# Performance work log

Hardware: AMD Instinct MI355X
Metric: run time of the kernel (lower is better)

Reference implementation:

```python
"""Bidirectional hybrid encoder trunk: DEPTH layers, each a single sandwich-normalised mixer sub-layer with two parallel token mixers.

Per layer:
  h = RMSNorm_pre(x)
  one combined input projection h @ W_in, whose columns are split into
    - mixer A (LongNet-style dilated sliding-window softmax attention, bidirectional, centred):
      3 head groups x 4 heads x 128 dims with (window, dilation) = (128,1), (512,4), (2048,16);
      partial rotary (theta 5e5) on the first 32 of 128 head dims; each query attends to
      offsets {-64d..64d step d} (keys gathered by stride via residue classes + banded blocks);
      the 3 group outputs are combined per head/position weighted by their softmax denominators
      (softmax over the groups' log-sum-exp values); then times SiLU(z_A) (width 512)
    - mixer B (GLA: gated linear attention, chunked, low-rank data-dependent decay), 4 heads,
      key dim 128 / value dim 256 per head; one forward scan (inclusive) + one backward scan
      (strictly future) with separate low-rank gate parameters, summed; per-head RMSNorm;
      times SiLU(z_B) (width 1024)
    - per-channel merge-gate logits (2 x D_MODEL) and the rank-16 gate down-projections of GLA
  each branch projected to D_MODEL, merged as sigmoid(g_A)*y_A + sigmoid(g_B)*y_B,
  one output projection, RMSNorm_post, residual add.
Input x: (BATCH, SEQ, D_MODEL) float32. Output: (BATCH, SEQ, D_MODEL).
"""
import jax, jax.numpy as jnp
from jax import lax
import numpy as np

D_MODEL = 1024
BATCH = 8
SEQ = 4096
DEPTH = 2

A_GROUPS = ((128, 1), (512, 4), (2048, 16))
A_HEADS = 4
A_HEAD_DIM = 128
A_WIDTH = A_HEADS * A_HEAD_DIM
ROPE_THETA = 500000.0
ROPE_DIM = A_HEAD_DIM // 4

B_HEADS = 4
B_KEY_DIM = D_MODEL // 2 // B_HEADS
B_VAL_DIM = D_MODEL // B_HEADS
B_KEY_WIDTH = B_HEADS * B_KEY_DIM
B_VAL_WIDTH = B_HEADS * B_VAL_DIM
GATE_RANK = 16
GATE_NORMALIZER = 16.0
GLA_CHUNK = 64

N_BRANCHES = 2
NORM_EPS = 1e-6
NEG_BIG = -1e30

IN_WIDTHS = (
    3 * len(A_GROUPS) * A_WIDTH,
    A_WIDTH,
    B_KEY_WIDTH,
    B_KEY_WIDTH,
    B_VAL_WIDTH,
    B_VAL_WIDTH,
    N_BRANCHES * D_MODEL,
    GATE_RANK,
    GATE_RANK,
)
IN_DIM = sum(IN_WIDTHS)


def rmsnorm(x, w):
    xf = x.astype(jnp.float32)
    y = xf * lax.rsqrt(jnp.mean(xf * xf, axis=-1, keepdims=True) + NORM_EPS)
    return (y * w.astype(jnp.float32)).astype(x.dtype)


def rope_partial(x, pos):
    inv_freq = ROPE_THETA ** (-jnp.arange(0, ROPE_DIM, 2, dtype=jnp.float32) / ROPE_DIM)
    ang = pos.astype(jnp.float32)[:, None] * inv_freq[None, :]
    cos = jnp.cos(ang)[None, :, None, :]
    sin = jnp.sin(ang)[None, :, None, :]
    xr = x[..., :ROPE_DIM].astype(jnp.float32)
    x1, x2 = jnp.split(xr, 2, axis=-1)
    rot = jnp.concatenate([x1 * cos - x2 * sin, x2 * cos + x1 * sin], axis=-1)
    return jnp.concatenate([rot.astype(x.dtype), x[..., ROPE_DIM:]], axis=-1)


def dilated_window_attention(q, k, v, dilation, half_span):
    """Each query i attends to keys i + dilation*m, |m| <= half_span, inside the sequence.
    q, k, v: (B, S, H, Dh). Returns output (B, S, H, Dh) and log-sum-exp (B, S, H) float32.
    Positions are split into `dilation` residue classes (contiguous stride gather); within a class
    the pattern is a band of half-width half_span, swept with banded blocks of size half_span."""
    B, S, H, Dh = q.shape
    L = S // dilation
    blk = half_span
    nb = -(-L // blk)
    Lp = nb * blk

    def to_classes(t):
        return t.reshape(B, L, dilation, H, Dh).transpose(0, 2, 3, 1, 4)

    qc = jnp.pad(to_classes(q), ((0, 0), (0, 0), (0, 0), (0, Lp - L), (0, 0)))
    qc = qc.reshape(B, dilation, H, nb, blk, Dh)

    def key_windows(t):
        tc = jnp.pad(to_classes(t), ((0, 0), (0, 0), (0, 0), (blk, Lp - L + blk), (0, 0)))
        tc = tc.reshape(B, dilation, H, nb + 2, blk, Dh)
        return jnp.concatenate([tc[:, :, :, :-2], tc[:, :, :, 1:-1], tc[:, :, :, 2:]], axis=4)

    kw = key_windows(k)
    vw = key_windows(v)

    s = jnp.einsum('bghnqe,bghnke->bghnqk', qc, kw).astype(jnp.float32) * (Dh ** -0.5)
    n_idx = jnp.arange(nb)[:, None, None]
    tq = n_idx * blk + jnp.arange(blk)[None, :, None]
    tk = (n_idx - 1) * blk + jnp.arange(3 * blk)[None, None, :]
    valid = (jnp.abs(tk - tq) <= half_span) & (tk >= 0) & (tk < L)
    s = jnp.where(valid, s, jnp.float32(NEG_BIG))
    lse = jax.nn.logsumexp(s, axis=-1)
    p = jnp.exp(s - lse[..., None])
    o = jnp.einsum('bghnqk,bghnke->bghnqe', p.astype(v.dtype), vw)

    o = o.reshape(B, dilation, H, Lp, Dh)[:, :, :, :L].transpose(0, 3, 1, 2, 4).reshape(B, S, H, Dh)
    lse = lse.reshape(B, dilation, H, Lp)[:, :, :, :L].transpose(0, 3, 1, 2).reshape(B, S, H)
    return o, lse


def gla_chunked(q, k, v, log_g, strict):
    """Gated linear attention, chunked form (float32).
    q, k, log_g: (B, H, S, dk); v: (B, H, S, dv). State S_t = diag(g_t) S_{t-1} + k_t^T v_t.
    strict=False: o_t = q_t S_t ; strict=True: o_t = q_t S_{t-1}."""
    B, H, S, dk = q.shape
    dv = v.shape[-1]
    C = GLA_CHUNK
    n = S // C
    q = q.reshape(B, H, n, C, dk)
    k = k.reshape(B, H, n, C, dk)
    v = v.reshape(B, H, n, C, dv)
    b = jnp.cumsum(log_g.reshape(B, H, n, C, dk), axis=3)
    q_dec = q * jnp.exp(b)
    k_inv = k * jnp.exp(-b)
    a = jnp.einsum('bhncd,bhnjd->bhncj', q_dec, k_inv)
    mask = jnp.tril(jnp.ones((C, C), dtype=bool), k=-1 if strict else 0)
    o_intra = jnp.einsum('bhncj,bhnje->bhnce', jnp.where(mask, a, 0.0), v)

    b_last = b[:, :, :, -1:, :]
    k_end = k * jnp.exp(b_last - b)
    chunk_decay = jnp.exp(b_last[:, :, :, 0, :])

    def step(state, xs):
        qd, ke, vv, dec = xs
        o = jnp.einsum('bhcd,bhde->bhce', qd, state)
        state = dec[..., None] * state + jnp.einsum('bhcd,bhce->bhde', ke, vv)
        return state, o

    xs = (jnp.moveaxis(q_dec, 2, 0), jnp.moveaxis(k_end, 2, 0),
          jnp.moveaxis(v, 2, 0), jnp.moveaxis(chunk_decay, 2, 0))
    _, o_inter = lax.scan(step, jnp.zeros((B, H, dk, dv), jnp.float32), xs)
    o = o_intra + jnp.moveaxis(o_inter, 0, 2)
    return o.reshape(B, H, S, dv)


def gla_gate(lr, w_up, b_up):
    logits = (jnp.einsum('bsr,rk->bsk', lr, w_up) + b_up).astype(jnp.float32)
    g = jax.nn.log_sigmoid(logits) / GATE_NORMALIZER
    Bsz, S, _ = g.shape
    return g.reshape(Bsz, S, B_HEADS, B_KEY_DIM).transpose(0, 2, 1, 3)


def hybrid_layer(x, pos, norm_pre, w_in, gate_up_fwd, gate_bias_fwd, gate_up_bwd, gate_bias_bwd,
                 gla_out_norm, w_branch_a, w_branch_b, w_out, norm_post):
    Bsz, S, _ = x.shape
    h = rmsnorm(x, norm_pre)
    proj = jnp.einsum('bsd,de->bse', h, w_in)
    splits = [int(c) for c in np.cumsum(IN_WIDTHS)[:-1]]
    a_qkv, z_a, qb, kb, vb, z_b, merge_logits, lr_f, lr_b = jnp.split(proj, splits, axis=-1)

    outs, lses = [], []
    a_qkv = a_qkv.reshape(Bsz, S, len(A_GROUPS), 3, A_HEADS, A_HEAD_DIM)
    for gi, (window, dilation) in enumerate(A_GROUPS):
        qg = rope_partial(a_qkv[:, :, gi, 0], pos)
        kg = rope_partial(a_qkv[:, :, gi, 1], pos)
        vg = a_qkv[:, :, gi, 2]
        o_g, lse_g = dilated_window_attention(qg, kg, vg, dilation, window // (2 * dilation))
        outs.append(o_g)
        lses.append(lse_g)
    w_groups = jax.nn.softmax(jnp.stack(lses, axis=0), axis=0)
    o_a = jnp.sum(w_groups[..., None] * jnp.stack(outs, axis=0).astype(jnp.float32), axis=0)
    y_a = o_a.reshape(Bsz, S, A_WIDTH).astype(x.dtype) * jax.nn.silu(z_a)

    def heads(t, d):
        return t.reshape(Bsz, S, B_HEADS, d).transpose(0, 2, 1, 3).astype(jnp.float32)
    q_gla = heads(qb, B_KEY_DIM) * (B_KEY_DIM ** -0.5)
    k_gla = heads(kb, B_KEY_DIM)
    v_gla = heads(vb, B_VAL_DIM)
    g_f = gla_gate(lr_f, gate_up_fwd, gate_bias_fwd)
    g_b = gla_gate(lr_b, gate_up_bwd, gate_bias_bwd)
    o_f = gla_chunked(q_gla, k_gla, v_gla, g_f, strict=False)
    flip = lambda t: jnp.flip(t, axis=2)
    o_bw = flip(gla_chunked(flip(q_gla), flip(k_gla), flip(v_gla), flip(g_b), strict=True))
    o_b = o_f + o_bw
    o_b = o_b * lax.rsqrt(jnp.mean(o_b * o_b, axis=-1, keepdims=True) + NORM_EPS) * gla_out_norm.astype(jnp.float32)
    y_b = o_b.transpose(0, 2, 1, 3).reshape(Bsz, S, B_VAL_WIDTH).astype(x.dtype) * jax.nn.silu(z_b)

    gate_a, gate_b = jnp.split(jax.nn.sigmoid(merge_logits), N_BRANCHES, axis=-1)
    merged = (gate_a * jnp.einsum('bse,ed->bsd', y_a, w_branch_a)
              + gate_b * jnp.einsum('bse,ed->bsd', y_b, w_branch_b))
    out = jnp.einsum('bsd,de->bse', merged, w_out)
    return x + rmsnorm(out, norm_post)


def setup_inputs(seed: int = 0) -> dict:
    key = jax.random.key(seed)
    ks = jax.random.split(key, 13)
    f32 = jnp.float32
    nrm = lambda k, shape, scale: jax.random.normal(k, shape, f32) * scale
    return {
        "x": nrm(ks[0], (BATCH, SEQ, D_MODEL), 1.0),
        "norm_pre": 1.0 + nrm(ks[1], (DEPTH, D_MODEL), 0.02),
        "w_in": nrm(ks[2], (DEPTH, D_MODEL, IN_DIM), D_MODEL ** -0.5),
        "gate_up_fwd": nrm(ks[3], (DEPTH, GATE_RANK, B_KEY_WIDTH), GATE_RANK ** -0.5),
        "gate_bias_fwd": nrm(ks[4], (DEPTH, B_KEY_WIDTH), 0.02),
        "gate_up_bwd": nrm(ks[5], (DEPTH, GATE_RANK, B_KEY_WIDTH), GATE_RANK ** -0.5),
        "gate_bias_bwd": nrm(ks[6], (DEPTH, B_KEY_WIDTH), 0.02),
        "gla_out_norm": 1.0 + nrm(ks[7], (DEPTH, B_VAL_DIM), 0.02),
        "w_branch_a": nrm(ks[8], (DEPTH, A_WIDTH, D_MODEL), A_WIDTH ** -0.5),
        "w_branch_b": nrm(ks[9], (DEPTH, B_VAL_WIDTH, D_MODEL), B_VAL_WIDTH ** -0.5),
        "w_out": nrm(ks[10], (DEPTH, D_MODEL, D_MODEL), D_MODEL ** -0.5),
        "norm_post": 1.0 + nrm(ks[11], (DEPTH, D_MODEL), 0.02),
    }


def reference(x, norm_pre, w_in, gate_up_fwd, gate_bias_fwd, gate_up_bwd, gate_bias_bwd,
              gla_out_norm, w_branch_a, w_branch_b, w_out, norm_post):
    pos = jnp.arange(x.shape[1], dtype=jnp.int32)
    for l in range(DEPTH):
        x = hybrid_layer(x, pos, norm_pre[l], w_in[l], gate_up_fwd[l], gate_bias_fwd[l],
                         gate_up_bwd[l], gate_bias_bwd[l], gla_out_norm[l], w_branch_a[l],
                         w_branch_b[l], w_out[l], norm_post[l])
    return x
```

## Files before the change

kernel.hip:

```cpp
#include <hip/hip_runtime.h>
#include <cstdio>
#include <cstdint>
__device__ __forceinline__ int fresh_lane() { int l; asm volatile("v_mbcnt_lo_u32_b32 %0, -1, 0\n\tv_mbcnt_hi_u32_b32 %0, -1, %0" : "=v"(l)); return l; }
namespace pg8 {
#define PG8_LAS __attribute__((address_space(3)))
typedef unsigned short bf16_t;
typedef short bf16x8 __attribute__((ext_vector_type(8)));
typedef float f32x4 __attribute__((ext_vector_type(4)));
typedef unsigned u32x4 __attribute__((ext_vector_type(4)));
constexpr int BM = 256, BK = 64, HALF = 128, HTB = HALF * BK * 2  , STAGE_BYTES = 8 * HTB, NXCD = 8, WGM = 8;

__host__ __device__ __forceinline__ int lds_byte(int r, int c) { const int st = (r >> 4) * 2 + (c >> 5), rr = r & 15, cc = c & 31, ob = rr * 64 + cc * 2; return st * 1024 + (ob ^ (((ob >> 9) & 1) << 5)); }
__host__ __device__ __forceinline__ void stage_rc(int b, int& R, int& C) { const int st = b / 1024, sb = b % 1024, swz = sb ^ (((sb >> 9) & 1) << 5); R = (st >> 1) * 16 + swz / 64; C = (st & 1) * 32 + (swz % 64) / 2; }
__host__ __device__ __forceinline__ int perm32(int rho) { const int n = rho >> 4, i = rho & 15; return 8 * (i >> 2) + 4 * n + (i & 3); }

struct Unit { int pm, pn; };
struct Gemm { const bf16_t* A; const bf16_t* Bt; int M, N, K; };

struct StaticOrder {
    int nM, nN, nwg, G, c;
    __host__ __device__ void init(int M, int N, int G_, int c_) { nM = M / BM; nN = N / BM; nwg = nM * nN; G = G_; c = c_; }
    __host__ __device__ bool next(int i, Unit& u) const {
        const long L = (long)i * G + c; if (L >= nwg) return false;
        int wgid = (int)L; { const int q = nwg / NXCD, r = nwg % NXCD, xcd = wgid % NXCD, off = wgid / NXCD; wgid = (xcd < r ? xcd * (q + 1) : r * (q + 1) + (xcd - r) * q) + off; }
        const int nig = WGM * nN, gid = wgid / nig, fm = gid * WGM, gsz = (nM - fm) < WGM ? (nM - fm) : WGM;
        u.pm = fm + ((wgid % nig) % gsz); u.pn = (wgid % nig) / gsz; return true;
    }
    __device__ __forceinline__ void a_ready(const Unit&) const {}
    __device__ __forceinline__ void done(const Unit&) const {}
};


__device__ __forceinline__ unsigned cvt_pk_bf16(float lo, float hi) { unsigned r; asm volatile("v_cvt_pk_bf16_f32 %0, %1, %2" : "=v"(r) : "v"(lo), "v"(hi)); return r; }
template <class Epi, class Sched, bool ALIGN_EPI = false, bool SP2 = false>
__device__ __forceinline__ void gemm_phase(PG8_LAS unsigned char* lds, const Gemm g, const Sched& S, const Epi& E, int wave_id) {
    const int lane = fresh_lane(), wid = wave_id, tid = wid * 64 + lane, wr = wid >> 2, wc = wid & 3, fr = lane & 15, fq = lane >> 4;
    const int K = g.K, nt = K / BK;
    unsigned voffA[2], voffB[2];
#pragma unroll
    for (int i = 0; i < 2; ++i) { int R, C; stage_rc(tid * 16 + i * 8192, R, C); const int Rb = Epi::PERM ? ((R & ~31) + perm32(R & 31)) : R;
        voffA[i] = (unsigned)(R * K + C) * 2u; voffB[i] = (unsigned)(Rb * K + C) * 2u; }
    const size_t kstep = (size_t)(BK * 2);
    const size_t hstep = (size_t)HALF * K * 2;
    const size_t tstep = 2 * hstep;
    const unsigned ldsw = (unsigned)wid * 1024u;
    const int aoff = lds_byte(wr * 64 + fr, fq * 8), boff = lds_byte(wc * 32 + fr, fq * 8);
#define PG8_SA(b, h) (((b) * 2 + (h)) * HTB)
#define PG8_SB(b, h) ((4 + (b) * 2 + (h)) * HTB)
#define PG8_STAGE(bufoff, gbase, voff) do { _Pragma("unroll") for (int _i = 0; _i < 2; ++_i) \
        __builtin_amdgcn_global_load_lds((const unsigned*)((const char*)(gbase) + (voff)[_i]), (PG8_LAS unsigned*)(lds + (bufoff) + ldsw + _i * 8192), 16, 0, 0); } while (0)
#define PG8_LDA(dst, b, h) do { _Pragma("unroll") for (int m = 0; m < 4; ++m) _Pragma("unroll") for (int k = 0; k < 2; ++k) dst[m][k] = *(const PG8_LAS bf16x8*)(lds + PG8_SA(b, h) + aoff + m * 2048 + k * 1024); } while (0)
#define PG8_LDB(dst, b, h) do { _Pragma("unroll") for (int n = 0; n < 2; ++n) _Pragma("unroll") for (int k = 0; k < 2; ++k) dst[n][k] = *(const PG8_LAS bf16x8*)(lds + PG8_SB(b, h) + boff + n * 2048 + k * 1024); } while (0)
#define PG8_MMA(ai, bj, At, Bt) do { __builtin_amdgcn_s_setprio(1); _Pragma("unroll") for (int m = 0; m < 4; ++m) _Pragma("unroll") for (int n = 0; n < 2; ++n) _Pragma("unroll") for (int k = 0; k < 2; ++k) \
        acc[ai][bj][m][n] = __builtin_amdgcn_mfma_f32_16x16x32_bf16(Bt[n][k], At[m][k], acc[ai][bj][m][n], 0, 0, 0); __builtin_amdgcn_s_setprio(0); } while (0)
#define PG8_WAIT_V(n) asm volatile("s_waitcnt vmcnt(" #n ")" ::: "memory")
#define PG8_WAIT_L(n) asm volatile("s_waitcnt lgkmcnt(" #n ")" ::: "memory")
#define PG8_BAR __builtin_amdgcn_s_barrier()
#define PG8_SCHED __builtin_amdgcn_sched_barrier(0)
    Unit cur, nxt; int ui = 0;
    if (!S.next(0, cur)) return;
    f32x4 acc[2][2][4][2];
#pragma unroll
    for (int a = 0; a < 2; ++a)
#pragma unroll
        for (int b = 0; b < 2; ++b)
#pragma unroll
            for (int m = 0; m < 4; ++m)
#pragma unroll
                for (int n = 0; n < 2; ++n) acc[a][b][m][n] = (f32x4){0.f, 0.f, 0.f, 0.f};
    bf16x8 At[4][2], B0[2][2], B1[2][2];
    const char* cA = (const char*)g.A + (size_t)cur.pm * tstep; const char* cB = (const char*)g.Bt + (size_t)cur.pn * tstep;
    S.a_ready(cur);
    if constexpr (SP2) {
        PG8_STAGE(PG8_SB(0, 0), cB, voffB); PG8_STAGE(PG8_SB(0, 1), cB + hstep, voffB); PG8_STAGE(PG8_SA(0, 0), cA, voffA); PG8_STAGE(PG8_SA(0, 1), cA + hstep, voffA);
        if (wr == 1) PG8_BAR;
        PG8_WAIT_V(2); PG8_BAR;
        PG8_STAGE(PG8_SB(1, 0), cB + kstep, voffB); PG8_STAGE(PG8_SA(1, 0), cA + kstep, voffA); PG8_STAGE(PG8_SB(1, 1), cB + hstep + kstep, voffB);
        PG8_WAIT_V(6); PG8_BAR;
    } else {
        PG8_STAGE(PG8_SB(0, 0), cB, voffB); PG8_STAGE(PG8_SA(0, 0), cA, voffA); PG8_STAGE(PG8_SB(0, 1), cB + hstep, voffB); PG8_STAGE(PG8_SA(0, 1), cA + hstep, voffA);
        if (wr == 1) PG8_BAR;
        PG8_WAIT_V(4); PG8_BAR;
        PG8_STAGE(PG8_SB(1, 0), cB + kstep, voffB); PG8_STAGE(PG8_SA(1, 0), cA + kstep, voffA); PG8_STAGE(PG8_SB(1, 1), cB + hstep + kstep, voffB);
        PG8_WAIT_V(6); PG8_BAR;
    }
    for (;;) {
        const bool has_next = S.next(ui + 1, nxt);
        const char* nA = has_next ? (const char*)g.A + (size_t)nxt.pm * tstep : cA; const char* nB = has_next ? (const char*)g.Bt + (size_t)nxt.pn * tstep : cB;
        for (int t = 0; t < nt; t += 2) {
            if constexpr (Epi::MIDT > 0) { if (t == Epi::MIDT) E.mid(acc, cur, wr, wc, fr, fq); }
            const bool last = (t == nt - 2);
            const char* a1 = cA + (size_t)(t + 1) * kstep;
            const char* a2 = last ? nA : cA + (size_t)(t + 2) * kstep; const char* b2 = last ? nB : cB + (size_t)(t + 2) * kstep;
            const char* a3 = a2 + kstep; const char* b3 = b2 + kstep;
            if (last && has_next) S.a_ready(nxt);
            if constexpr (SP2) {
            PG8_LDB(B0, 0, 0); PG8_LDB(B1, 0, 1); PG8_SCHED; PG8_LDA(At, 0, 0); PG8_STAGE(PG8_SA(1, 1), a1 + hstep, voffA);
            PG8_WAIT_V(8); PG8_WAIT_L(0); PG8_BAR; PG8_MMA(0, 0, At, B0); PG8_MMA(0, 1, At, B1); PG8_BAR; PG8_SCHED;
            PG8_LDA(At, 0, 1); PG8_STAGE(PG8_SB(0, 0), b2, voffB); PG8_STAGE(PG8_SB(0, 1), b2 + hstep, voffB); PG8_STAGE(PG8_SA(0, 0), a2, voffA);
            PG8_WAIT_V(8); PG8_WAIT_L(0); PG8_BAR; PG8_MMA(1, 0, At, B0); PG8_MMA(1, 1, At, B1); PG8_BAR; PG8_SCHED;
            PG8_LDB(B0, 1, 0); PG8_LDB(B1, 1, 1); PG8_SCHED; PG8_LDA(At, 1, 0); PG8_STAGE(PG8_SA(0, 1), a2 + hstep, voffA);
            PG8_WAIT_V(8); PG8_WAIT_L(0); PG8_BAR; PG8_MMA(0, 0, At, B0); PG8_MMA(0, 1, At, B1); PG8_BAR; PG8_SCHED;
            PG8_LDA(At, 1, 1); PG8_STAGE(PG8_SB(1, 0), b3, voffB); PG8_STAGE(PG8_SB(1, 1), b3 + hstep, voffB); PG8_STAGE(PG8_SA(1, 0), a3, voffA);
            PG8_WAIT_V(8); PG8_WAIT_L(0); PG8_BAR; PG8_MMA(1, 0, At, B0); PG8_MMA(1, 1, At, B1); PG8_BAR; PG8_SCHED;
            } else {
            PG8_LDB(B0, 0, 0); PG8_SCHED; PG8_LDA(At, 0, 0); PG8_STAGE(PG8_SA(1, 1), a1 + hstep, voffA);
            PG8_WAIT_L(8); PG8_BAR; PG8_WAIT_L(0); PG8_MMA(0, 0, At, B0); PG8_BAR; PG8_SCHED;
            PG8_LDB(B1, 0, 1); PG8_STAGE(PG8_SB(0, 0), b2, voffB);
            PG8_BAR; PG8_WAIT_L(0); PG8_MMA(0, 1, At, B1); PG8_BAR;
            PG8_LDA(At, 0, 1); PG8_STAGE(PG8_SA(0, 0), a2, voffA);
            PG8_BAR; PG8_WAIT_L(0); PG8_MMA(1, 0, At, B0); PG8_BAR; PG8_SCHED;
            PG8_STAGE(PG8_SB(0, 1), b2 + hstep, voffB);
            PG8_WAIT_V(6); PG8_BAR; PG8_MMA(1, 1, At, B1); PG8_BAR;
            PG8_LDB(B0, 1, 0); PG8_SCHED; PG8_LDA(At, 1, 0); PG8_STAGE(PG8_SA(0, 1), a2 + hstep, voffA);
            PG8_WAIT_L(8); PG8_BAR; PG8_WAIT_L(0); PG8_MMA(0, 0, At, B0); PG8_BAR; PG8_SCHED;
            PG8_LDB(B1, 1, 1); PG8_STAGE(PG8_SB(1, 0), b3, voffB);
            PG8_BAR; PG8_WAIT_L(0); PG8_MMA(0, 1, At, B1); PG8_BAR;
            PG8_LDA(At, 1, 1); PG8_STAGE(PG8_SA(1, 0), a3, voffA);
            PG8_BAR; PG8_WAIT_L(0); PG8_MMA(1, 0, At, B0); PG8_BAR; PG8_SCHED;
            PG8_STAGE(PG8_SB(1, 1), b3 + hstep, voffB);
            PG8_WAIT_V(6); PG8_BAR; PG8_MMA(1, 1, At, B1); PG8_BAR;
            }
        }
        if constexpr (ALIGN_EPI) { if (wr == 0) PG8_BAR; }
        if constexpr (!Epi::AFTER_DRAIN) { E(acc, cur, wr, wc, fr, fq); S.done(cur); }
        if (!has_next) break;
#pragma unroll
        for (int a = 0; a < 2; ++a)
#pragma unroll
            for (int b = 0; b < 2; ++b)
#pragma unroll
                for (int m = 0; m < 4; ++m)
#pragma unroll
                    for (int n = 0; n < 2; ++n) acc[a][b][m][n] = (f32x4){0.f, 0.f, 0.f, 0.f};
        cur = nxt; cA = nA; cB = nB; ++ui;
        if constexpr (ALIGN_EPI) { if (wr == 1) PG8_BAR; }
    }
    PG8_WAIT_V(0);
    if constexpr (!ALIGN_EPI) { if (wr == 0) PG8_BAR; }
    PG8_BAR;
    if constexpr (Epi::AFTER_DRAIN) { E.fused(acc, cur, wr, wc, fr, fq, lds, wid, lane); S.done(cur); }
#undef PG8_SA
#undef PG8_SB
#undef PG8_STAGE
#undef PG8_LDA
#undef PG8_LDB
#undef PG8_MMA
#undef PG8_WAIT_V
#undef PG8_WAIT_L
#undef PG8_BAR
#undef PG8_SCHED
}
}

#define LAS __attribute__((address_space(3)))
typedef unsigned short bf16_t;
typedef short bf16x8 __attribute__((ext_vector_type(8)));
typedef short s16x4 __attribute__((ext_vector_type(4)));
typedef float f32x4 __attribute__((ext_vector_type(4)));
typedef float f32x2 __attribute__((ext_vector_type(2)));
typedef unsigned u32x4 __attribute__((ext_vector_type(4)));
typedef unsigned u32x2 __attribute__((ext_vector_type(2)));

constexpr int NWAVES = 8, NTHR = 512;
constexpr int T = 32768, DM = 1024, SEQ = 4096, NB = 8;
constexpr int IN_DIM = 10272;
constexpr int NWIN_TILES = 41, NWIN = NWIN_TILES * 256;
constexpr float NORM_EPS = 1e-6f;
constexpr float QSCALE = 0.08838834764831845f;

constexpr size_t MiB = 1u << 20;
constexpr size_t WS_CTL = 0;
constexpr size_t WS_WIN = 1 * MiB;
constexpr size_t WIN_BYTES = (size_t)NWIN * 1024 * 2;
constexpr size_t WS_WA = 42 * MiB;
constexpr size_t WS_WB = 44 * MiB;
constexpr size_t WS_WO = 48 * MiB;
constexpr size_t WS_ROPEC = 52 * MiB, WS_ROPES = WS_ROPEC + 256 * 1024;
constexpr size_t WS_LSE = 53 * MiB;
constexpr size_t WS_LR = 55 * MiB;
constexpr size_t WS_ROWSS = 59 * MiB;
constexpr size_t WS_H = 62 * MiB;
constexpr size_t WS_X = 126 * MiB;
constexpr size_t X_QO = WS_X + 0 * MiB, X_KA = WS_X + 96 * MiB, X_VA = WS_X + 192 * MiB, X_ZA = WS_X + 288 * MiB;
constexpr size_t X_GQ = WS_X + 96 * MiB, X_GK = WS_X + 128 * MiB, X_GVL = WS_X + 160 * MiB, X_GVH = WS_X + 352 * MiB, X_BF = WS_X + 0 * MiB, X_BB = WS_X + 32 * MiB;
constexpr size_t X_OF = WS_X + 192 * MiB, X_OB = WS_X + 288 * MiB;
constexpr int OF_LD = 1536, OF_C0 = 512;
constexpr size_t X_ZB = WS_X + 0 * MiB, X_GA = WS_X + 64 * MiB, X_GB = WS_X + 128 * MiB, X_OUT = WS_X + 0 * MiB;
constexpr size_t WS_END = WS_X + 384 * MiB;

constexpr int LDS_BYTES = 147456;

__device__ __forceinline__ float bf2f(unsigned v) { return __uint_as_float(v << 16); }
__device__ __forceinline__ float bflo(unsigned w) { return __uint_as_float(w << 16); }
__device__ __forceinline__ float bfhi(unsigned w) { return __uint_as_float(w & 0xffff0000u); }
typedef __bf16 bf16x2_t __attribute__((ext_vector_type(2)));
__device__ __forceinline__ unsigned pk2(float lo, float hi) { f32x2 v = {lo, hi}; bf16x2_t b = __builtin_convertvector(v, bf16x2_t); return __builtin_bit_cast(unsigned, b); }
template <int M> __device__ __forceinline__ float xsum(float v) {
    if constexpr (M < 32) return v + __builtin_bit_cast(float, __builtin_amdgcn_ds_swizzle(__builtin_bit_cast(int, v), (M << 10) | 0x1F));
    else { const unsigned u = __builtin_bit_cast(unsigned, v); auto r = __builtin_amdgcn_permlane32_swap(u, u, false, false); return __builtin_bit_cast(float, r[0]) + __builtin_bit_cast(float, r[1]); }
}
template <int M> __device__ __forceinline__ float xmax(float v) {
    if constexpr (M < 32) return fmaxf(v, __builtin_bit_cast(float, __builtin_amdgcn_ds_swizzle(__builtin_bit_cast(int, v), (M << 10) | 0x1F)));
    else { const unsigned u = __builtin_bit_cast(unsigned, v); auto r = __builtin_amdgcn_permlane32_swap(u, u, false, false); return fmaxf(__builtin_bit_cast(float, r[0]), __builtin_bit_cast(float, r[1])); }
}
__device__ __forceinline__ float wave_sum(float v) { v += __shfl_xor(v, 1); v += __shfl_xor(v, 2); v += __shfl_xor(v, 4); v += __shfl_xor(v, 8); v += __shfl_xor(v, 16); v += __shfl_xor(v, 32); return v; }
__device__ __forceinline__ float sigmoidf_(float x) { return __builtin_amdgcn_rcpf(1.0f + __builtin_amdgcn_exp2f(-1.4426950408889634f * x)); }

struct EpiProj {
    static constexpr bool PERM = true, AFTER_DRAIN = false; static constexpr int MIDT = 0;
    int tau0; unsigned char* ws; const float* ropec; const float* ropes;
    __device__ __forceinline__ void operator()(const f32x4 (&acc)[2][2][4][2], const pg8::Unit& u, int wr, int wc, int fr, int fq) const {
        const int tau = tau0 + u.pn;
        int mode = 0, ldc = 512, colt = 0, dsh = 0; bf16_t* base = nullptr;
        if (tau < 18) { const int g = tau / 6, t = (tau % 6) >> 1, half = tau & 1; colt = half * 256; dsh = 2 * g;
                        base = (bf16_t*)(ws + (t == 0 ? X_QO : (t == 1 ? X_KA : X_VA)) + (size_t)g * 32 * MiB); mode = t < 2 ? 3 : 0; }
        else if (tau < 20) { base = (bf16_t*)(ws + X_ZA); colt = (tau - 18) * 256; mode = 1; }
        else if (tau < 22) { base = (bf16_t*)(ws + X_GQ); colt = (tau - 20) * 256; }
        else if (tau < 24) { base = (bf16_t*)(ws + X_GK); colt = (tau - 22) * 256; }
        else if (tau < 28) { base = (bf16_t*)(ws + (tau < 26 ? X_GVL : X_GVH)); colt = ((tau - 24) & 1) * 256; }
        else if (tau == 28) { mode = 4; }
        else if (tau < 33) { base = (bf16_t*)(ws + X_ZB); ldc = 1024; colt = (tau - 29) * 256; mode = 1; }
        else if (tau < 37) { base = (bf16_t*)(ws + X_GA); ldc = 1024; colt = (tau - 33) * 256; mode = 2; }
        else { base = (bf16_t*)(ws + X_GB); ldc = 1024; colt = (tau - 37) * 256; mode = 2; }
        const int row0 = u.pm * 256 + wr * 64 + fr;
        if (mode == 4) {
            if (wc == 0) { float* LR = (float*)(ws + WS_LR);
#pragma unroll
                for (int ai = 0; ai < 2; ++ai)
#pragma unroll
                    for (int m = 0; m < 4; ++m) { float* rp = LR + (size_t)(row0 + ai * 128 + m * 16) * 32 + 8 * fq;
                        *(f32x4*)(rp) = acc[ai][0][m][0]; *(f32x4*)(rp + 4) = acc[ai][0][m][1]; } }
            return;
        }
        const int col0 = colt + wc * 32 + 8 * fq;
#pragma unroll
        for (int ai = 0; ai < 2; ++ai) {
            f32x4 csv[4], snv[4];
            if (mode == 3 && wc == 0) {
#pragma unroll
                for (int m = 0; m < 4; ++m) { const int pos = (row0 + ai * 128 + m * 16) & (SEQ - 1); csv[m] = *(const f32x4*)(ropec + pos * 16 + 4 * fq); snv[m] = *(const f32x4*)(ropes + pos * 16 + 4 * fq); } }
#pragma unroll
            for (int m = 0; m < 4; ++m) { const int row = row0 + ai * 128 + m * 16;
                const int srow = (row & ~(SEQ - 1)) | (((row & ((1 << dsh) - 1)) << (12 - dsh)) | ((row & (SEQ - 1)) >> dsh));
                bf16_t* rowp = base + (size_t)srow * ldc + col0;
                const f32x4 cs = csv[m], sn = snv[m];
#pragma unroll
                for (int bj = 0; bj < 2; ++bj) { f32x4 v0 = acc[ai][bj][m][0], v1 = acc[ai][bj][m][1];
                    if (mode == 1) {
#pragma unroll
                        for (int j = 0; j < 4; ++j) { v0[j] = v0[j] * sigmoidf_(v0[j]); v1[j] = v1[j] * sigmoidf_(v1[j]); } }
                    else if (mode == 2) {
#pragma unroll
                        for (int j = 0; j < 4; ++j) { v0[j] = sigmoidf_(v0[j]); v1[j] = sigmoidf_(v1[j]); } }
                    else if (mode == 3 && wc == 0) {
                        f32x4 a = v0, b = v1;
                        v0[0] = a[0] * cs[0] - a[1] * sn[0]; v0[1] = a[1] * cs[0] + a[0] * sn[0]; v0[2] = a[2] * cs[1] - a[3] * sn[1]; v0[3] = a[3] * cs[1] + a[2] * sn[1];
                        v1[0] = b[0] * cs[2] - b[1] * sn[2]; v1[1] = b[1] * cs[2] + b[0] * sn[2]; v1[2] = b[2] * cs[3] - b[3] * sn[3]; v1[3] = b[3] * cs[3] + b[2] * sn[3]; }
                    u32x4 w; w.x = pk2(v0[0], v0[1]); w.y = pk2(v0[2], v0[3]); w.z = pk2(v1[0], v1[1]); w.w = pk2(v1[2], v1[3]);
                    *(u32x4*)(rowp + bj * 128) = w; } } }
    }
};
struct EpiMerge {
    static constexpr bool PERM = true, AFTER_DRAIN = false; static constexpr int MIDT = 8;
    const bf16_t* GA; const bf16_t* GB; bf16_t* O;
    __device__ __forceinline__ void mid(f32x4 (&acc)[2][2][4][2], const pg8::Unit& u, int wr, int wc, int fr, int fq) const {
        int row0 = u.pm * 256 + wr * 64 + fr; const int col0 = u.pn * 256 + wc * 32 + 8 * fq;
#pragma unroll
        for (int ai = 0; ai < 2; ++ai)
#pragma unroll
            for (int mh = 0; mh < 2; ++mh) {
                asm volatile("" : "+v"(row0));
                u32x4 ga[2][2], gb[2][2];
#pragma unroll
                for (int m2 = 0; m2 < 2; ++m2) { const size_t off = (size_t)(row0 + ai * 128 + (2 * mh + m2) * 16) * 1024 + col0;
#pragma unroll
                    for (int bj = 0; bj < 2; ++bj) { ga[m2][bj] = *(const u32x4*)(GA + off + bj * 128); gb[m2][bj] = *(const u32x4*)(GB + off + bj * 128); } }
#pragma unroll
                for (int m2 = 0; m2 < 2; ++m2)
#pragma unroll
                    for (int bj = 0; bj < 2; ++bj) { const u32x4 a = ga[m2][bj], b = gb[m2][bj]; f32x4& v0 = acc[ai][bj][2 * mh + m2][0]; f32x4& v1 = acc[ai][bj][2 * mh + m2][1];
                        v0[0] *= bflo(a.x) * __builtin_amdgcn_rcpf(bflo(b.x)); v0[1] *= bfhi(a.x) * __builtin_amdgcn_rcpf(bfhi(b.x));
                        v0[2] *= bflo(a.y) * __builtin_amdgcn_rcpf(bflo(b.y)); v0[3] *= bfhi(a.y) * __builtin_amdgcn_rcpf(bfhi(b.y));
                        v1[0] *= bflo(a.z) * __builtin_amdgcn_rcpf(bflo(b.z)); v1[1] *= bfhi(a.z) * __builtin_amdgcn_rcpf(bfhi(b.z));
                        v1[2] *= bflo(a.w) * __builtin_amdgcn_rcpf(bflo(b.w)); v1[3] *= bfhi(a.w) * __builtin_amdgcn_rcpf(bfhi(b.w)); }
                asm volatile("" ::: "memory"); }
    }
    __device__ __forceinline__ void operator()(const f32x4 (&acc)[2][2][4][2], const pg8::Unit& u, int wr, int wc, int fr, int fq) const {
        int row0 = u.pm * 256 + wr * 64 + fr; const int col0 = u.pn * 256 + wc * 32 + 8 * fq;
#pragma unroll
        for (int ai = 0; ai < 2; ++ai) {
            asm volatile("" : "+v"(row0));
            u32x4 g[4][2];
#pragma unroll
            for (int m = 0; m < 4; ++m) { const size_t off = (size_t)(row0 + ai * 128 + m * 16) * 1024 + col0;
#pragma unroll
                for (int bj = 0; bj < 2; ++bj) g[m][bj] = *(const u32x4*)(GB + off + bj * 128); }
#pragma unroll
            for (int m = 0; m < 4; ++m) { const size_t off = (size_t)(row0 + ai * 128 + m * 16) * 1024 + col0;
#pragma unroll
                for (int bj = 0; bj < 2; ++bj) { const u32x4 gg = g[m][bj]; const f32x4 v0 = acc[ai][bj][m][0], v1 = acc[ai][bj][m][1];
                    u32x4 w; w.x = pk2(v0[0] * bflo(gg.x), v0[1] * bfhi(gg.x)); w.y = pk2(v0[2] * bflo(gg.y), v0[3] * bfhi(gg.y)); w.z = pk2(v1[0] * bflo(gg.z), v1[1] * bfhi(gg.z)); w.w = pk2(v1[2] * bflo(gg.w), v1[3] * bfhi(gg.w));
                    *(u32x4*)(O + off + bj * 128) = w; } }
            asm volatile("" ::: "memory"); }
    }
};
struct EpiOut {
    static constexpr bool PERM = true, AFTER_DRAIN = false; static constexpr int MIDT = 0;
    bf16_t* O; float* rowss;
    __device__ __forceinline__ void operator()(const f32x4 (&acc)[2][2][4][2], const pg8::Unit& u, int wr, int wc, int fr, int fq) const {
        const int row0 = u.pm * 256 + wr * 64 + fr, col0 = u.pn * 256 + wc * 32 + 8 * fq;
#pragma unroll
        for (int ai = 0; ai < 2; ++ai)
#pragma unroll
            for (int m = 0; m < 4; ++m) { const int row = row0 + ai * 128 + m * 16; const size_t off = (size_t)row * 1024 + col0; float s = 0.f;
#pragma unroll
                for (int bj = 0; bj < 2; ++bj) { const f32x4 v0 = acc[ai][bj][m][0], v1 = acc[ai][bj][m][1];
                    s += (v0[0] * v0[0] + v0[1] * v0[1]) + (v0[2] * v0[2] + v0[3] * v0[3]) + (v1[0] * v1[0] + v1[1] * v1[1]) + (v1[2] * v1[2] + v1[3] * v1[3]);
                    u32x4 w; w.x = pk2(v0[0], v0[1]); w.y = pk2(v0[2], v0[3]); w.z = pk2(v1[0], v1[1]); w.w = pk2(v1[2], v1[3]);
                    *(u32x4*)(O + off + bj * 128) = w; }
                s += __shfl_xor(s, 16); s += __shfl_xor(s, 32);
                if (fq == 0) rowss[(size_t)row * 16 + u.pn * 4 + wc] = s; }
    }
};

struct Args { const float* in[12]; float* out; unsigned char* ws; int ph_lo, ph_hi; };

struct Frame { LAS unsigned char* lds; int tid, lane, wave, G, bid; };

__device__ __forceinline__ int win_src(int np, float& sc) {
    sc = 1.f; const int tau = np >> 8, c = np & 255;
    if (tau < 18) { const int g = np / 1536, rem = np % 1536, t = rem / 512, hc = rem % 512, h = hc >> 7, d = hc & 127;
        int ds = d; if (t < 2 && d < 32) ds = (d & 1) ? 16 + (d >> 1) : (d >> 1);
        if (t == 0) sc = QSCALE;
        return g * 1536 + t * 512 + h * 128 + ds; }
    if (tau < 20) return 4608 + (np - 18 * 256);
    if (tau < 22) { sc = QSCALE; return 5120 + (np - 20 * 256); }
    if (tau < 24) return 5632 + (np - 22 * 256);
    if (tau < 28) return 6144 + (np - 24 * 256);
    if (tau == 28) return c < 32 ? 10240 + c : -1;
    if (tau < 33) return 7168 + (np - 29 * 256);
    return 8192 + (np - 33 * 256);
}
template <bool IS_WIN> __device__ __forceinline__ void transpose_item(const float* W, int K, int Nsrc, int Ndst, bf16_t* WT, LAS float* scr, int item, int lane, int ldd = 0, int koff = 0) {
    if (ldd == 0) ldd = K;
    const int nblk = Ndst / 32, kb = item / nblk, nb = item % nblk, k0 = 64 * kb, n0 = 32 * nb;
    const int np = n0 + (lane & 31); float sc = 1.f; int src = np; if (IS_WIN) src = win_src(np, sc);
#pragma unroll 8
    for (int i = 0; i < 32; ++i) { const int kk = 2 * i + (lane >> 5); float v = 0.f; if (src >= 0) v = W[(size_t)(k0 + kk) * Nsrc + src] * sc; scr[kk * 33 + (lane & 31)] = v; }
    asm volatile("s_waitcnt lgkmcnt(0)" ::: "memory");
    const int c = lane & 7;
#pragma unroll
    for (int j = 0; j < 4; ++j) { const int n = (lane >> 3) + 8 * j; const LAS float* s = scr + (8 * c) * 33 + n;
        u32x4 o; o.x = pk2(s[0 * 33], s[1 * 33]); o.y = pk2(s[2 * 33], s[3 * 33]); o.z = pk2(s[4 * 33], s[5 * 33]); o.w = pk2(s[6 * 33], s[7 * 33]);
        *(u32x4*)(WT + (size_t)(n0 + n) * ldd + koff + k0 + 8 * c) = o; }
    asm volatile("s_waitcnt lgkmcnt(0)" ::: "memory");
}
__device__ __forceinline__ void phase_prologue(const Frame& F, const Args& a) {
    LAS float* scr = (LAS float*)(F.lds + F.wave * 16384);
    const int gw = F.bid * NWAVES + F.wave, NGW = F.G * NWAVES;
    constexpr int I_WIN = 16 * (NWIN / 32), I_WA = 8 * 32, I_WB = 16 * 32, I_WO = 16 * 32, I_L = I_WIN + I_WA + I_WB + I_WO;
    for (int it = gw; it < 2 * I_L; it += NGW) {
        const int l = it / I_L; int r = it % I_L;
        if (r < I_WIN) { transpose_item<true>(a.in[2] + (size_t)l * 1024 * IN_DIM, 1024, IN_DIM, NWIN, (bf16_t*)(a.ws + WS_WIN + l * WIN_BYTES), scr, r, F.lane); continue; } r -= I_WIN;
        if (r < I_WA) { transpose_item<false>(a.in[8] + (size_t)l * 512 * 1024, 512, 1024, 1024, (bf16_t*)(a.ws + WS_WA + l * 3 * MiB), scr, r, F.lane, 1536, 0); continue; } r -= I_WA;
        if (r < I_WB) { transpose_item<false>(a.in[9] + (size_t)l * 1024 * 1024, 1024, 1024, 1024, (bf16_t*)(a.ws + WS_WA + l * 3 * MiB), scr, r, F.lane, 1536, 512); continue; } r -= I_WB;
        transpose_item<false>(a.in[10] + (size_t)l * 1024 * 1024, 1024, 1024, 1024, (bf16_t*)(a.ws + WS_WO + l * 2 * MiB), scr, r, F.lane);
    }
    float* rc = (float*)(a.ws + WS_ROPEC); float* rs = (float*)(a.ws + WS_ROPES);
    for (int e = F.bid * NTHR + F.tid; e < SEQ * 16; e += F.G * NTHR) { const int pos = e >> 4, i = e & 15;
        const float inv = (float)pow(500000.0, -(double)(2 * i) / 32.0); const float ang = (float)pos * inv;
        rc[e] = (float)cos((double)ang); rs[e] = (float)sin((double)ang); }
}

__device__ __forceinline__ void phase_prep(const Frame& F, const Args& a, int mode, const float* xprev, float* xout, const float* wpost, const float* wpre) {
    const int gw = F.bid * NWAVES + F.wave, NGW = F.G * NWAVES;
    const bf16_t* OUT = (const bf16_t*)(a.ws + X_OUT); const float* rowss = (const float*)(a.ws + WS_ROWSS); bf16_t* H = (bf16_t*)(a.ws + WS_H);
    f32x4 wpo[4], wpr[4];
#pragma unroll
    for (int j = 0; j < 4; ++j) { wpo[j] = (mode != 0) ? *((const f32x4*)wpost + F.lane + 64 * j) : (f32x4){0.f, 0.f, 0.f, 0.f}; wpr[j] = (mode != 2) ? *((const f32x4*)wpre + F.lane + 64 * j) : (f32x4){0.f, 0.f, 0.f, 0.f}; }
    for (int row0 = gw; row0 < T; row0 += 2 * NGW) {
        f32x4 v[2][4]; u32x2 ov[2][4]; float ssv[2];
#pragma unroll
        for (int rr = 0; rr < 2; ++rr) { const int row = row0 + rr * NGW; const f32x4* xr = (const f32x4*)(xprev + (size_t)row * DM) + F.lane;
#pragma unroll
            for (int j = 0; j < 4; ++j) v[rr][j] = __builtin_nontemporal_load(xr + 64 * j);
            if (mode != 0) { ssv[rr] = rowss[(size_t)row * 16 + (F.lane & 15)]; const u32x2* orow = (const u32x2*)(OUT + (size_t)row * DM) + F.lane;
#pragma unroll
                for (int j = 0; j < 4; ++j) ov[rr][j] = __builtin_nontemporal_load(orow + 64 * j); } }
#pragma unroll
        for (int rr = 0; rr < 2; ++rr) { const int row = row0 + rr * NGW;
            if (mode != 0) {
                float ss = ssv[rr];
                ss += __shfl_xor(ss, 1); ss += __shfl_xor(ss, 2); ss += __shfl_xor(ss, 4); ss += __shfl_xor(ss, 8);
                const float rstd = __builtin_amdgcn_rsqf(ss * (1.0f / DM) + NORM_EPS);
#pragma unroll
                for (int j = 0; j < 4; ++j) { const u32x2 o = ov[rr][j]; const f32x4 w = wpo[j];
                    v[rr][j][0] += bflo(o.x) * rstd * w[0]; v[rr][j][1] += bfhi(o.x) * rstd * w[1]; v[rr][j][2] += bflo(o.y) * rstd * w[2]; v[rr][j][3] += bfhi(o.y) * rstd * w[3]; }
                f32x4* xo = (f32x4*)(xout + (size_t)row * DM) + F.lane;
#pragma unroll
                for (int j = 0; j < 4; ++j) __builtin_nontemporal_store(v[rr][j], xo + 64 * j);
            }
            if (mode != 2) {
                float s = 0.f;
#pragma unroll
                for (int j = 0; j < 4; ++j) s += (v[rr][j][0] * v[rr][j][0] + v[rr][j][1] * v[rr][j][1]) + (v[rr][j][2] * v[rr][j][2] + v[rr][j][3] * v[rr][j][3]);
                const float rstd = __builtin_amdgcn_rsqf(wave_sum(s) * (1.0f / DM) + NORM_EPS);
                u32x2* ho = (u32x2*)(H + (size_t)row * DM) + F.lane;
#pragma unroll
                for (int j = 0; j < 4; ++j) { const f32x4 w = wpr[j]; u32x2 o;
                    o.x = pk2(v[rr][j][0] * rstd * w[0], v[rr][j][1] * rstd * w[1]); o.y = pk2(v[rr][j][2] * rstd * w[2], v[rr][j][3] * rstd * w[3]); ho[64 * j] = o; }
            }
        }
    }
}

#define LDS_BARRIER() do { asm volatile("s_waitcnt lgkmcnt(0)" ::: "memory"); __builtin_amdgcn_s_barrier(); asm volatile("" ::: "memory"); } while (0)
constexpr int GP_Q = 0, GP_K = 65536, GP_LR = 131072;
__device__ __forceinline__ void phase_gla_pre(const Frame& F, const Args& a, int layer) {
    const int tid = F.tid, dir = tid >> 8, c2 = (tid & 255) * 2;
    LAS unsigned char* lds = F.lds;
    const float* LR = (const float*)(a.ws + WS_LR);
    bf16_t* GQ = (bf16_t*)(a.ws + X_GQ); bf16_t* GK = (bf16_t*)(a.ws + X_GK);
    bf16_t* QDo = dir ? GQ : (bf16_t*)(a.ws + X_BF); bf16_t* KIo = dir ? GK : (bf16_t*)(a.ws + X_BB);
    float* DEC = (float*)(a.ws + WS_ROWSS);
    const float* Wup = (dir ? a.in[5] : a.in[3]) + (size_t)layer * 16 * 512; const float* bias = (dir ? a.in[6] : a.in[4]) + (size_t)layer * 512;
    f32x2 w[16];
#pragma unroll
    for (int i = 0; i < 16; ++i) w[i] = *(const f32x2*)(Wup + i * 512 + c2);
    const f32x2 bz = *(const f32x2*)(bias + c2);
    for (int item = F.bid; item < NB * 64; item += F.G) {
        const size_t tok0 = (size_t)item * 64;
        __syncthreads();
#pragma unroll
        for (int i = 0; i < 8; ++i) { const int c = tid + 512 * i, r = c >> 6, ch = c & 63;
            *(LAS u32x4*)(lds + GP_Q + r * 1024 + ch * 16) = __builtin_nontemporal_load((const u32x4*)(GQ + (tok0 + r) * 512 + ch * 8));
            *(LAS u32x4*)(lds + GP_K + r * 1024 + ch * 16) = __builtin_nontemporal_load((const u32x4*)(GK + (tok0 + r) * 512 + ch * 8)); }
        *(LAS f32x4*)(lds + GP_LR + 16 * tid) = *(const f32x4*)(LR + tok0 * 32 + 4 * tid);
        __syncthreads();
        f32x2 accum = {0.f, 0.f};
#pragma unroll 4
        for (int s0 = 0; s0 < 64; ++s0) { const int t = dir ? 63 - s0 : s0;
            const LAS f32x4* lr4 = (const LAS f32x4*)(lds + GP_LR + t * 128 + dir * 64);
            f32x2 xa = bz, xb = {0.f, 0.f}, xc = {0.f, 0.f}, xd = {0.f, 0.f};
            { const f32x4 l0 = lr4[0], l1 = lr4[1], l2 = lr4[2], l3 = lr4[3];
              xa += w[0] * l0[0]; xb += w[4] * l1[0]; xc += w[8] * l2[0]; xd += w[12] * l3[0];
              xa += w[1] * l0[1]; xb += w[5] * l1[1]; xc += w[9] * l2[1]; xd += w[13] * l3[1];
              xa += w[2] * l0[2]; xb += w[6] * l1[2]; xc += w[10] * l2[2]; xd += w[14] * l3[2];
              xa += w[3] * l0[3]; xb += w[7] * l1[3]; xc += w[11] * l2[3]; xd += w[15] * l3[3]; }
            const f32x2 x = (xa + xb) + (xc + xd);
            const float ls0 = fminf(x[0], 0.f) - 0.6931471805599453f * __builtin_amdgcn_logf(1.0f + __builtin_amdgcn_exp2f(-1.4426950408889634f * fabsf(x[0])));
            const float ls1 = fminf(x[1], 0.f) - 0.6931471805599453f * __builtin_amdgcn_logf(1.0f + __builtin_amdgcn_exp2f(-1.4426950408889634f * fabsf(x[1])));
            accum[0] += ls0 * (1.0f / 16.0f); accum[1] += ls1 * (1.0f / 16.0f);
            const float e0 = __builtin_amdgcn_exp2f(1.4426950408889634f * accum[0]), e1 = __builtin_amdgcn_exp2f(1.4426950408889634f * accum[1]);
            const float i0 = __builtin_amdgcn_rcpf(e0), i1 = __builtin_amdgcn_rcpf(e1);
            const unsigned qw = *(const LAS unsigned*)(lds + GP_Q + t * 1024 + c2 * 2), kw = *(const LAS unsigned*)(lds + GP_K + t * 1024 + c2 * 2);
            *(unsigned*)(QDo + (tok0 + t) * 512 + c2) = pk2(bflo(qw) * e0, bfhi(qw) * e1);
            *(unsigned*)(KIo + (tok0 + t) * 512 + c2) = pk2(bflo(kw) * i0, bfhi(kw) * i1);
        }
        *(f32x2*)(DEC + ((size_t)dir * NB * 64 + item) * 512 + c2) = (f32x2){__builtin_amdgcn_exp2f(1.4426950408889634f * accum[0]), __builtin_amdgcn_exp2f(1.4426950408889634f * accum[1])};
    }
}

constexpr int GS_STR = 272, GS_KSTR = 288, GS_VSTR = 160;
constexpr int GS_QD = 0, GS_KI = 64 * GS_STR, GS_V = GS_KI + 64 * GS_KSTR, GS_DEC = GS_V + 64 * GS_VSTR, GS_BUF = GS_DEC + 512;
constexpr int GS_ST = 2 * GS_BUF, GS_STB = 64 * GS_STR;
__device__ __forceinline__ s16x4 trread(const LAS unsigned char* p) { return __builtin_bit_cast(s16x4, __builtin_amdgcn_ds_read_tr16_b64_v4i16((LAS s16x4*)p)); }
__device__ __forceinline__ bf16x8 cat8(s16x4 lo, s16x4 hi) { return (bf16x8){lo[0], lo[1], lo[2], lo[3], hi[0], hi[1], hi[2], hi[3]}; }
__device__ __forceinline__ bf16x8 pack8(const f32x4& a, const f32x4& b) { u32x4 w; w.x = pk2(a[0], a[1]); w.y = pk2(a[2], a[3]); w.z = pk2(b[0], b[1]); w.w = pk2(b[2], b[3]); return __builtin_bit_cast(bf16x8, w); }

#define GS_LANE_VARS() const int lane = lane0, fr = lane & 15, fq = lane >> 4; (void)fr; (void)fq
#define GS_LOAD_CHUNK(ch) do { const int ch_ = (ch); const unsigned char* q_ = qdb + (size_t)ch_ * 65536 + lqk; const unsigned char* k_ = kib + (size_t)ch_ * 65536 + lqk; const unsigned char* v_ = gvb + (size_t)ch_ * 65536 + lv; \
        pq[0] = *(const u32x4*)(q_); pq[1] = *(const u32x4*)(q_ + 128); pq[2] = *(const u32x4*)(q_ + 8192); pq[3] = *(const u32x4*)(q_ + 8192 + 128); \
        pk[0] = *(const u32x4*)(k_); pk[1] = *(const u32x4*)(k_ + 128); pk[2] = *(const u32x4*)(k_ + 8192); pk[3] = *(const u32x4*)(k_ + 8192 + 128); \
        pv[0] = __builtin_nontemporal_load((const u32x4*)(v_)); pv[1] = __builtin_nontemporal_load((const u32x4*)(v_ + 8192)); \
        if (lane < 32) pdec = *(const float*)(decb + (size_t)ch_ * 2048 + (32 * sw + lane) * 4); } while (0)
#define GS_STAGE(bufi) do { LAS unsigned char* nl_ = F.lds + (bufi) * GS_BUF; LAS unsigned char* p_ = nl_ + GS_QD + ra * GS_STR + ci; LAS unsigned char* k2_ = nl_ + GS_KI + ra * GS_KSTR + ci; LAS unsigned char* v2_ = nl_ + GS_V + ra * GS_VSTR + ci; \
        *(LAS u32x4*)(p_) = pq[0]; *(LAS u32x4*)(p_ + 128) = pq[1]; *(LAS u32x4*)(p_ + 8 * GS_STR) = pq[2]; *(LAS u32x4*)(p_ + 8 * GS_STR + 128) = pq[3]; \
        *(LAS u32x4*)(k2_) = pk[0]; *(LAS u32x4*)(k2_ + 128) = pk[1]; *(LAS u32x4*)(k2_ + 8 * GS_KSTR) = pk[2]; *(LAS u32x4*)(k2_ + 8 * GS_KSTR + 128) = pk[3]; \
        *(LAS u32x4*)(v2_) = pv[0]; *(LAS u32x4*)(v2_ + 8 * GS_VSTR) = pv[1]; if (lane < 32) *(LAS float*)(nl_ + GS_DEC + (32 * sw + lane) * 4) = pdec; } while (0)
#define GS_STAGE_VARS() const int ra = 16 * sw + (lane >> 3), ci = (lane & 7) * 16; const unsigned lqk = (unsigned)(ra * 1024 + ci), lv = lqk

template <bool HEAVY>
__device__ __forceinline__ void gs_out_loop(const Frame& F, const int lane0, const int cb, const int dir, const int sA, const int sB, unsigned char* ob, const int OLD) {
            float mk[2][4];
            {   GS_LANE_VARS(); const int sD = HEAVY ? sB : sA, c = 16 * cb + fr;
#pragma unroll
                for (int jj = 0; jj < 2; ++jj)
#pragma unroll
                    for (int r = 0; r < 4; ++r) { const int j = 32 * sD + 16 * jj + 4 * fq + r; mk[jj][r] = (dir ? (j > c) : (j <= c)) ? 1.f : 0.f; } }
            u32x2 ow[4] = {{0u, 0u}, {0u, 0u}, {0u, 0u}, {0u, 0u}}; unsigned char* oc = ob;
            __syncthreads();
            for (int step = 0; step < 64; ++step) {
                GS_LANE_VARS();
                const int chunk = dir ? 63 - step : step;
                const LAS unsigned char* lds = F.lds + (step & 1) * GS_BUF;
                const LAS unsigned char* stR = F.lds + GS_ST + (step & 1) * GS_STB;
                bf16x8 qb[4], stf[4][4], kaA[2][4], kaB[2][4], viA[4], viB[4];
#pragma unroll
                for (int ks = 0; ks < 4; ++ks) qb[ks] = *(const LAS bf16x8*)(lds + GS_QD + (16 * cb + fr) * GS_STR + (32 * ks + 8 * fq) * 2);
#pragma unroll
                for (int jj = 0; jj < 2; ++jj)
#pragma unroll
                    for (int ks = 0; ks < 4; ++ks) kaA[jj][ks] = *(const LAS bf16x8*)(lds + GS_KI + (32 * sA + 16 * jj + fr) * GS_KSTR + (32 * ks + 8 * fq) * 2);
                if constexpr (HEAVY) {
#pragma unroll
                    for (int jj = 0; jj < 2; ++jj)
#pragma unroll
                        for (int ks = 0; ks < 4; ++ks) kaB[jj][ks] = *(const LAS bf16x8*)(lds + GS_KI + (32 * sB + 16 * jj + fr) * GS_KSTR + (32 * ks + 8 * fq) * 2);
                }
#pragma unroll
                for (int t = 0; t < 4; ++t)
#pragma unroll
                    for (int ks = 0; ks < 4; ++ks) stf[t][ks] = *(const LAS bf16x8*)(stR + (16 * t + fr) * GS_STR + (32 * ks + 8 * fq) * 2);
                const LAS unsigned char* vb = lds + GS_V + (4 * fq + (fr >> 2)) * GS_VSTR + (4 * (fr & 3)) * 2;
#pragma unroll
                for (int t = 0; t < 4; ++t) viA[t] = cat8(trread(vb + (32 * sA) * GS_VSTR + 32 * t), trread(vb + (32 * sA + 16) * GS_VSTR + 32 * t));
                if constexpr (HEAVY) {
#pragma unroll
                    for (int t = 0; t < 4; ++t) viB[t] = cat8(trread(vb + (32 * sB) * GS_VSTR + 32 * t), trread(vb + (32 * sB + 16) * GS_VSTR + 32 * t));
                }
                if (step > 0) { const unsigned lo = (unsigned)((16 * cb + fr) * OLD + 4 * fq) * 2u;
#pragma unroll
                    for (int t = 0; t < 4; ++t) __builtin_nontemporal_store(ow[t], (u32x2*)(oc + lo + 32 * t)); }
                f32x4 atA[2] = {(f32x4){0.f, 0.f, 0.f, 0.f}, (f32x4){0.f, 0.f, 0.f, 0.f}}, atB[2] = {(f32x4){0.f, 0.f, 0.f, 0.f}, (f32x4){0.f, 0.f, 0.f, 0.f}};
#pragma unroll
                for (int ks = 0; ks < 4; ++ks)
#pragma unroll
                    for (int jj = 0; jj < 2; ++jj) atA[jj] = __builtin_amdgcn_mfma_f32_16x16x32_bf16(kaA[jj][ks], qb[ks], atA[jj], 0, 0, 0);
                if constexpr (HEAVY) {
#pragma unroll
                    for (int ks = 0; ks < 4; ++ks)
#pragma unroll
                        for (int jj = 0; jj < 2; ++jj) atB[jj] = __builtin_amdgcn_mfma_f32_16x16x32_bf16(kaB[jj][ks], qb[ks], atB[jj], 0, 0, 0);
                }
                f32x4 oT[4];
#pragma unroll
                for (int t = 0; t < 4; ++t) oT[t] = (f32x4){0.f, 0.f, 0.f, 0.f};
#pragma unroll
                for (int ks = 0; ks < 4; ++ks)
#pragma unroll
                    for (int t = 0; t < 4; ++t) oT[t] = __builtin_amdgcn_mfma_f32_16x16x32_bf16(stf[t][ks], qb[ks], oT[t], 0, 0, 0);
                if constexpr (HEAVY) {
#pragma unroll
                    for (int jj = 0; jj < 2; ++jj)
#pragma unroll
                        for (int r = 0; r < 4; ++r) atB[jj][r] *= mk[jj][r];
                    const bf16x8 pfA = pack8(atA[0], atA[1]), pfB = pack8(atB[0], atB[1]);
#pragma unroll
                    for (int t = 0; t < 4; ++t) oT[t] = __builtin_amdgcn_mfma_f32_16x16x32_bf16(viA[t], pfA, oT[t], 0, 0, 0);
#pragma unroll
                    for (int t = 0; t < 4; ++t) oT[t] = __builtin_amdgcn_mfma_f32_16x16x32_bf16(viB[t], pfB, oT[t], 0, 0, 0);
                } else {
#pragma unroll
                    for (int jj = 0; jj < 2; ++jj)
#pragma unroll
                        for (int r = 0; r < 4; ++r) atA[jj][r] *= mk[jj][r];
                    const bf16x8 pfA = pack8(atA[0], atA[1]);
#pragma unroll
                    for (int t = 0; t < 4; ++t) oT[t] = __builtin_amdgcn_mfma_f32_16x16x32_bf16(viA[t], pfA, oT[t], 0, 0, 0);
                }
#pragma unroll
                for (int t = 0; t < 4; ++t) { ow[t].x = pk2(oT[t][0], oT[t][1]); ow[t].y = pk2(oT[t][2], oT[t][3]); }
                oc = ob + (size_t)chunk * 64 * OLD * 2;
                LDS_BARRIER();
            }
            {   GS_LANE_VARS(); const unsigned lo = (unsigned)((16 * cb + fr) * OLD + 4 * fq) * 2u;
#pragma unroll
                for (int t = 0; t < 4; ++t) *(u32x2*)(oc + lo + 32 * t) = ow[t]; }
}

__device__ __forceinline__ void phase_gla_scan(const Frame& F, const Args& a) {
    const int lane0 = F.lane, wid = F.wave;
    for (int u = F.bid; u < 256; u += F.G) {
        const int slot = u >> 3, dvq = slot & 3, grp = (u & 7) * 8 + (slot >> 2), dir = grp & 1, h = (grp >> 1) & 3, b = grp >> 3;
        const unsigned char* qdb = a.ws + (dir ? X_GQ : X_BF) + ((size_t)b * SEQ * 512 + h * 128) * 2; const unsigned char* kib = a.ws + (dir ? X_GK : X_BB) + ((size_t)b * SEQ * 512 + h * 128) * 2;
        const unsigned char* gvb = a.ws + (h < 2 ? X_GVL : X_GVH) + ((size_t)b * SEQ * 512 + (h & 1) * 256 + dvq * 64) * 2;
        const unsigned char* decb = a.ws + WS_ROWSS + (((size_t)dir * NB * 64 + (size_t)b * 64) * 512 + h * 128) * 4;
        const int OLD = dir ? 1024 : OF_LD;
        unsigned char* ob = a.ws + (dir ? X_OB : X_OF) + ((size_t)b * SEQ * OLD + (dir ? 0 : OF_C0) + h * 256 + dvq * 64) * 2;
        __syncthreads();
        {   GS_LANE_VARS(); const int tid = wid * 64 + lane;
            LAS unsigned char* p = F.lds + GS_ST + (tid >> 3) * GS_STR + (tid & 7) * 16; *(LAS u32x4*)p = (u32x4){0u, 0u, 0u, 0u}; *(LAS u32x4*)(p + 128) = (u32x4){0u, 0u, 0u, 0u}; }
        if (wid < 4) {
            const int cb = wid;
            const int sA = dir ? 1 : 0, sB = 1 - sA;
            const bool both = dir ? (cb <= 1) : (cb >= 2);
            if (both) { __builtin_amdgcn_s_setprio(2); gs_out_loop<true>(F, lane0, cb, dir, sA, sB, ob, OLD); __builtin_amdgcn_s_setprio(0); } else gs_out_loop<false>(F, lane0, cb, dir, sA, sB, ob, OLD);
        } else {
            const int sw = wid - 4;
            u32x4 pq[4], pk[4], pv[2]; float pdec = 0.f;
            {   GS_LANE_VARS(); GS_STAGE_VARS(); GS_LOAD_CHUNK(dir ? 63 : 0); GS_STAGE(0); GS_LOAD_CHUNK(dir ? 62 : 1); }
            f32x4 S[2][4];
#pragma unroll
            for (int d = 0; d < 2; ++d)
#pragma unroll
                for (int t = 0; t < 4; ++t) S[d][t] = (f32x4){0.f, 0.f, 0.f, 0.f};
            __syncthreads();
            for (int step = 0; step < 64; ++step) {
                GS_LANE_VARS();
                const LAS unsigned char* lds = F.lds + (step & 1) * GS_BUF;
                LAS unsigned char* stW = F.lds + GS_ST + ((step + 1) & 1) * GS_STB;
                bf16x8 kef[2][2], vi[4][2];
                const LAS unsigned char* vb = lds + GS_V + (4 * fq + (fr >> 2)) * GS_VSTR + (4 * (fr & 3)) * 2;
#pragma unroll
                for (int t = 0; t < 4; ++t) { vi[t][0] = cat8(trread(vb + 32 * t), trread(vb + 16 * GS_VSTR + 32 * t)); vi[t][1] = cat8(trread(vb + 32 * GS_VSTR + 32 * t), trread(vb + 48 * GS_VSTR + 32 * t)); }
#pragma unroll
                for (int d = 0; d < 2; ++d) { const LAS unsigned char* kb = lds + GS_KI + (4 * fq + (fr >> 2)) * GS_KSTR + (32 * sw + 16 * d + 4 * (fr & 3)) * 2;
                    kef[d][0] = cat8(trread(kb), trread(kb + 16 * GS_KSTR)); kef[d][1] = cat8(trread(kb + 32 * GS_KSTR), trread(kb + 48 * GS_KSTR)); }
                f32x4 dcv[2];
#pragma unroll
                for (int d = 0; d < 2; ++d) dcv[d] = *(const LAS f32x4*)(lds + GS_DEC + (32 * sw + 16 * d + 4 * fq) * 4);
#pragma unroll
                for (int sidx = 0; sidx < 2; ++sidx)
#pragma unroll
                    for (int d = 0; d < 2; ++d)
#pragma unroll
                        for (int t = 0; t < 4; ++t) S[d][t] = __builtin_amdgcn_mfma_f32_16x16x32_bf16(kef[d][sidx], vi[t][sidx], S[d][t], 0, 0, 0);
#pragma unroll
                for (int d = 0; d < 2; ++d)
#pragma unroll
                    for (int t = 0; t < 4; ++t) { S[d][t] = S[d][t] * dcv[d]; u32x2 w; w.x = pk2(S[d][t][0], S[d][t][1]); w.y = pk2(S[d][t][2], S[d][t][3]);
                        *(LAS u32x2*)(stW + (16 * t + fr) * GS_STR + (32 * sw + 16 * d + 4 * fq) * 2) = w; }
                {   GS_STAGE_VARS();
                    if (step < 63) GS_STAGE((step + 1) & 1);
                    if (step < 62) GS_LOAD_CHUNK(dir ? 61 - step : step + 2); }
                LDS_BARRIER();
            }
        }
    }
}

__device__ __forceinline__ void phase_comb_b(const Frame& F, const Args& a, int layer) {
    const int gw = F.bid * NWAVES + F.wave, NGW = F.G * NWAVES;
    bf16_t* OF = (bf16_t*)(a.ws + X_OF); const bf16_t* OB = (const bf16_t*)(a.ws + X_OB); const bf16_t* ZB = (const bf16_t*)(a.ws + X_ZB);
    const float* wn = a.in[7] + (size_t)layer * 256 + 8 * (F.lane & 31);
    const f32x4 w0 = *(const f32x4*)wn, w1 = *(const f32x4*)(wn + 4);
    for (int tok0 = gw; tok0 < T; tok0 += 2 * NGW) {
        u32x4 f[4], bq[4], z[4];
#pragma unroll
        for (int q = 0; q < 4; ++q) { const int tok = tok0 + (q >> 1) * NGW, hh = q & 1; const size_t off = (size_t)tok * 1024 + hh * 512 + 8 * F.lane, offf = (size_t)tok * OF_LD + OF_C0 + hh * 512 + 8 * F.lane;
            f[q] = __builtin_nontemporal_load((const u32x4*)(OF + offf)); bq[q] = __builtin_nontemporal_load((const u32x4*)(OB + off)); z[q] = __builtin_nontemporal_load((const u32x4*)(ZB + off)); }
#pragma unroll
        for (int q = 0; q < 4; ++q) { const int tok = tok0 + (q >> 1) * NGW, hh = q & 1; const size_t offf = (size_t)tok * OF_LD + OF_C0 + hh * 512 + 8 * F.lane;
            float o[8];
            o[0] = bflo(f[q].x) + bflo(bq[q].x); o[1] = bfhi(f[q].x) + bfhi(bq[q].x); o[2] = bflo(f[q].y) + bflo(bq[q].y); o[3] = bfhi(f[q].y) + bfhi(bq[q].y);
            o[4] = bflo(f[q].z) + bflo(bq[q].z); o[5] = bfhi(f[q].z) + bfhi(bq[q].z); o[6] = bflo(f[q].w) + bflo(bq[q].w); o[7] = bfhi(f[q].w) + bfhi(bq[q].w);
            float ss = (o[0] * o[0] + o[1] * o[1]) + (o[2] * o[2] + o[3] * o[3]) + (o[4] * o[4] + o[5] * o[5]) + (o[6] * o[6] + o[7] * o[7]);
            ss += __shfl_xor(ss, 1); ss += __shfl_xor(ss, 2); ss += __shfl_xor(ss, 4); ss += __shfl_xor(ss, 8); ss += __shfl_xor(ss, 16);
            const float rstd = __builtin_amdgcn_rsqf(ss * (1.0f / 256.0f) + NORM_EPS);
            u32x4 y;
            y.x = pk2(o[0] * rstd * w0[0] * bflo(z[q].x), o[1] * rstd * w0[1] * bfhi(z[q].x)); y.y = pk2(o[2] * rstd * w0[2] * bflo(z[q].y), o[3] * rstd * w0[3] * bfhi(z[q].y));
            y.z = pk2(o[4] * rstd * w1[0] * bflo(z[q].z), o[5] * rstd * w1[1] * bfhi(z[q].z)); y.w = pk2(o[6] * rstd * w1[2] * bflo(z[q].w), o[7] * rstd * w1[3] * bfhi(z[q].w));
            *(u32x4*)(OF + offf) = y; }
    }
}

__device__ __forceinline__ void phase_comb_a(const Frame& F, const Args& a, int ch0, int nch) {
    const float* LSE = (const float*)(a.ws + WS_LSE); const bf16_t* ZA = (const bf16_t*)(a.ws + X_ZA); bf16_t* YA = (bf16_t*)(a.ws + X_OF);
    const int head = F.lane >> 4;
    for (int ch = ch0; ch < ch0 + nch; ++ch) {
#pragma unroll 1
        for (int trip = 0; trip < 2; ++trip) {
            const int tokb = ch * 32 + F.wave + 16 * trip;
            float l0[2], l1[2], l2[2]; u32x4 a0[2], a1[2], a2[2], z[2];
#pragma unroll
            for (int rr = 0; rr < 2; ++rr) { const int tok = tokb + 8 * rr; const size_t off = (size_t)tok * 512 + 8 * F.lane;
                const int sq = tok & (SEQ - 1), bb = tok & ~(SEQ - 1); const int t1 = bb | ((sq & 3) << 10) | (sq >> 2), t2 = bb | ((sq & 15) << 8) | (sq >> 4);
                const size_t off1 = (size_t)t1 * 512 + 8 * F.lane, off2 = (size_t)t2 * 512 + 8 * F.lane;
                l0[rr] = LSE[(size_t)tok * 4 + head]; l1[rr] = LSE[(size_t)T * 4 + (size_t)t1 * 4 + head]; l2[rr] = LSE[(size_t)2 * T * 4 + (size_t)t2 * 4 + head];
                a0[rr] = __builtin_nontemporal_load((const u32x4*)((const bf16_t*)(a.ws + X_QO) + off)); a1[rr] = __builtin_nontemporal_load((const u32x4*)((const bf16_t*)(a.ws + X_QO + 32 * MiB) + off1)); a2[rr] = __builtin_nontemporal_load((const u32x4*)((const bf16_t*)(a.ws + X_QO + 64 * MiB) + off2));
                z[rr] = __builtin_nontemporal_load((const u32x4*)(ZA + off)); }
#pragma unroll
            for (int rr = 0; rr < 2; ++rr) { const int tok = tokb + 8 * rr;
                const float mx = fmaxf(l0[rr], fmaxf(l1[rr], l2[rr]));
                float w0 = __builtin_amdgcn_exp2f(1.4426950408889634f * (l0[rr] - mx)), w1 = __builtin_amdgcn_exp2f(1.4426950408889634f * (l1[rr] - mx)), w2 = __builtin_amdgcn_exp2f(1.4426950408889634f * (l2[rr] - mx));
                const float inv = __builtin_amdgcn_rcpf(w0 + w1 + w2); w0 *= inv; w1 *= inv; w2 *= inv;
                const u32x4 p = a0[rr], q = a1[rr], r = a2[rr], zz = z[rr];
                u32x4 y;
                y.x = pk2((w0 * bflo(p.x) + w1 * bflo(q.x) + w2 * bflo(r.x)) * bflo(zz.x), (w0 * bfhi(p.x) + w1 * bfhi(q.x) + w2 * bfhi(r.x)) * bfhi(zz.x));
                y.y = pk2((w0 * bflo(p.y) + w1 * bflo(q.y) + w2 * bflo(r.y)) * bflo(zz.y), (w0 * bfhi(p.y) + w1 * bfhi(q.y) + w2 * bfhi(r.y)) * bfhi(zz.y));
                y.z = pk2((w0 * bflo(p.z) + w1 * bflo(q.z) + w2 * bflo(r.z)) * bflo(zz.z), (w0 * bfhi(p.z) + w1 * bfhi(q.z) + w2 * bfhi(r.z)) * bfhi(zz.z));
                y.w = pk2((w0 * bflo(p.w) + w1 * bflo(q.w) + w2 * bflo(r.w)) * bflo(zz.w), (w0 * bfhi(p.w) + w1 * bfhi(q.w) + w2 * bfhi(r.w)) * bfhi(zz.w));
                *(u32x4*)(YA + (size_t)tok * OF_LD + 8 * F.lane) = y; }
        }
    }
}

constexpr int AT_STR = 272, AT_VSTR = 288, AT_K = 0, AT_V = 256 * AT_STR;
__device__ __forceinline__ void phase_attn(const Frame& F, const Args& a, unsigned* qctr) {
    const int tid = F.tid, lane = F.lane, wid = F.wave, fr = lane & 15, fq = lane >> 4;
    LAS unsigned char* lds = F.lds;
    constexpr int NU = 3072, NRUN = NU / 4;
    u32x4 pk[8], pv[8];
    auto geom = [&](int ug, int& g, int& d, int& L, int& r, int& jj, int& h, int& b) { g = ug >> 10; const int u = ug & 1023; d = (g == 0) ? 1 : (g == 1 ? 4 : 16); L = SEQ / d; const int upc = L / 128;
        const int cls = u & 31; r = cls / upc; jj = cls % upc; h = (u >> 5) & 3; b = u >> 7; };
    auto prefetch = [&](int ug, bool reuse) {
        int g, d, L, r, jj, h, b; geom(ug, g, d, L, r, jj, h, b);
        const bf16_t* KA = (const bf16_t*)(a.ws + X_KA + (size_t)g * 32 * MiB); const bf16_t* VA = (const bf16_t*)(a.ws + X_VA + (size_t)g * 32 * MiB);
        const int tk0 = 128 * jj - 64; const size_t tokb = (size_t)b * SEQ + (size_t)r * L;
        if (!reuse) {
#pragma unroll
            for (int i = 0; i < 4; ++i) { const int c = tid + 512 * i, row = c >> 4, ch = c & 15, tk = tk0 + row; const int tkc = tk < 0 ? 0 : (tk >= L ? L - 1 : tk);
                const size_t go = (tokb + (size_t)tkc) * 512 + h * 128 + ch * 8; pk[i] = *(const u32x4*)(KA + go); pv[i] = *(const u32x4*)(VA + go); } }
#pragma unroll
        for (int i = 4; i < 8; ++i) { const int c = tid + 512 * i, row = c >> 4, ch = c & 15, tk = tk0 + row; const int tkc = tk < 0 ? 0 : (tk >= L ? L - 1 : tk);
            const size_t go = (tokb + (size_t)tkc) * 512 + h * 128 + ch * 8; pk[i] = *(const u32x4*)(KA + go); pv[i] = *(const u32x4*)(VA + go); }
    };
    volatile LAS unsigned* qslot = (volatile LAS unsigned*)(F.lds + LDS_BYTES - 256 + 64);
    int R = F.bid;
    if (R < NRUN) prefetch(4 * R, false);
    while (R < NRUN) {
      int Rn = NRUN;
#pragma unroll 1
      for (int k = 0; k < 4; ++k) {
        const int ug = 4 * R + k;
        int g, d, L, r, jj, h, b; geom(ug, g, d, L, r, jj, h, b);
        const bool reuse = (k > 0) && (jj > 0);
        bf16_t* QO = (bf16_t*)(a.ws + X_QO + (size_t)g * 32 * MiB); float* LSEg = (float*)(a.ws + WS_LSE) + (size_t)g * T * 4;
        const int t0 = 128 * jj, tk0 = t0 - 64;
        const size_t tokb = (size_t)b * SEQ + (size_t)r * L;
        LDS_BARRIER();
        if (k == 3) Rn = (int)*qslot;
        if (!reuse) {
#pragma unroll
            for (int i = 0; i < 4; ++i) { const int c = tid + 512 * i, slot = (tk0 + (c >> 4)) & 255, ch = c & 15;
                *(LAS u32x4*)(lds + AT_K + slot * AT_STR + ch * 16) = pk[i]; *(LAS u32x4*)(lds + AT_V + slot * AT_VSTR + ch * 16) = pv[i]; } }
#pragma unroll
        for (int i = 4; i < 8; ++i) { const int c = tid + 512 * i, slot = (tk0 + (c >> 4)) & 255, ch = c & 15;
            *(LAS u32x4*)(lds + AT_K + slot * AT_STR + ch * 16) = pk[i]; *(LAS u32x4*)(lds + AT_V + slot * AT_VSTR + ch * 16) = pv[i]; }
        const int tq = t0 + 16 * wid + fr; const size_t qoff = (tokb + (size_t)tq) * 512 + h * 128;
        bf16x8 qf[4];
#pragma unroll
        for (int ks = 0; ks < 4; ++ks) qf[ks] = *(const bf16x8*)(QO + qoff + 32 * ks + 8 * fq);
        if (k < 3) { int g2, d2, L2, r2, jj2, h2, b2; geom(ug + 1, g2, d2, L2, r2, jj2, h2, b2); prefetch(ug + 1, jj2 > 0); }
        else if (Rn < NRUN) prefetch(4 * Rn, false);
        LDS_BARRIER();
        unsigned pulled = (unsigned)NRUN; if (k == 0 && tid == 0) pulled = (unsigned)F.G + __hip_atomic_fetch_add(qctr, 1u, __ATOMIC_RELAXED, __HIP_MEMORY_SCOPE_AGENT);
        f32x4 s[10]; float m = -1e30f;
        const LAS unsigned char* kbase = lds + AT_K + fr * AT_STR + (8 * fq) * 2;
        const int ktile0 = tk0 + 16 * wid;
        bf16x8 kfa[8], kfb[8];
#define LOADK(dst, kt0) do { _Pragma("unroll") for (int q_ = 0; q_ < 8; ++q_) { const int kt_ = (kt0) + (q_ >> 2); if (kt_ < 9) dst[q_] = *(const LAS bf16x8*)(kbase + ((ktile0 + 16 * kt_) & 255) * AT_STR + (q_ & 3) * 64); } } while (0)
#define MMAK(src, kt0) do { _Pragma("unroll") for (int q_ = 0; q_ < 8; ++q_) { const int kt_ = (kt0) + (q_ >> 2); if (kt_ < 9) s[kt_] = __builtin_amdgcn_mfma_f32_16x16x32_bf16(src[q_], qf[q_ & 3], s[kt_], 0, 0, 0); } } while (0)
#pragma unroll
        for (int kt = 0; kt < 10; ++kt) s[kt] = (f32x4){0.f, 0.f, 0.f, 0.f};
        LOADK(kfa, 0); __builtin_amdgcn_sched_barrier(0);
        LOADK(kfb, 2); __builtin_amdgcn_sched_barrier(0); MMAK(kfa, 0); __builtin_amdgcn_sched_barrier(0);
        LOADK(kfa, 4); __builtin_amdgcn_sched_barrier(0); MMAK(kfb, 2); __builtin_amdgcn_sched_barrier(0);
        LOADK(kfb, 6); __builtin_amdgcn_sched_barrier(0); MMAK(kfa, 4); __builtin_amdgcn_sched_barrier(0);
        LOADK(kfa, 8); __builtin_amdgcn_sched_barrier(0); MMAK(kfb, 6); __builtin_amdgcn_sched_barrier(0);
        MMAK(kfa, 8);
#undef LOADK
#undef MMAK
#pragma unroll
        for (int kt = 0; kt < 9; ++kt)
#pragma unroll
            for (int rg = 0; rg < 4; ++rg) { const int diff = 16 * kt + 4 * fq + rg - 64 - fr, tk = tk0 + 16 * wid + 16 * kt + 4 * fq + rg;
                const bool valid = (diff >= -64) && (diff <= 64) && (tk >= 0) && (tk < L);
                if (!valid) s[kt][rg] = -1e30f; m = fmaxf(m, s[kt][rg]); }
        m = fmaxf(m, __shfl_xor(m, 16)); m = fmaxf(m, __shfl_xor(m, 32));
        float l = 0.f;
#pragma unroll
        for (int kt = 0; kt < 9; ++kt)
#pragma unroll
            for (int rg = 0; rg < 4; ++rg) { const float p = __builtin_amdgcn_exp2f(1.4426950408889634f * (s[kt][rg] - m)); s[kt][rg] = p; l += p; }
        l += __shfl_xor(l, 16); l += __shfl_xor(l, 32);
        bf16x8 pf[5];
#pragma unroll
        for (int sidx = 0; sidx < 5; ++sidx) pf[sidx] = pack8(s[2 * sidx], s[2 * sidx + 1]);
        const float invl = __builtin_amdgcn_rcpf(l);
        int vr[10];
#pragma unroll
        for (int sidx = 0; sidx < 5; ++sidx) { const int r1 = tk0 + 16 * wid + 32 * sidx + 4 * fq + (fr >> 2), r2 = r1 + 16; vr[2 * sidx] = (r1 & 255) * AT_VSTR; vr[2 * sidx + 1] = (r2 & 255) * AT_VSTR; }
        const LAS unsigned char* vbase = lds + AT_V + (4 * (fr & 3)) * 2;
        bf16x8 vfa[5], vfb[5];
#define LOADV(dst, t) do { _Pragma("unroll") for (int q_ = 0; q_ < 5; ++q_) dst[q_] = cat8(trread(vbase + vr[2 * q_] + (t) * 32), trread(vbase + vr[2 * q_ + 1] + (t) * 32)); } while (0)
#define MMAV(src, t) do { f32x4 o_ = {0.f, 0.f, 0.f, 0.f}; _Pragma("unroll") for (int q_ = 0; q_ < 5; ++q_) o_ = __builtin_amdgcn_mfma_f32_16x16x32_bf16(src[q_], pf[q_], o_, 0, 0, 0); \
            u32x2 w_; w_.x = pk2(o_[0] * invl, o_[1] * invl); w_.y = pk2(o_[2] * invl, o_[3] * invl); *(u32x2*)(QO + qoff + 16 * (t) + 4 * fq) = w_; } while (0)
        LOADV(vfa, 0); __builtin_amdgcn_sched_barrier(0);
        LOADV(vfb, 1); __builtin_amdgcn_sched_barrier(0); MMAV(vfa, 0); __builtin_amdgcn_sched_barrier(0);
        LOADV(vfa, 2); __builtin_amdgcn_sched_barrier(0); MMAV(vfb, 1); __builtin_amdgcn_sched_barrier(0);
        LOADV(vfb, 3); __builtin_amdgcn_sched_barrier(0); MMAV(vfa, 2); __builtin_amdgcn_sched_barrier(0);
        LOADV(vfa, 4); __builtin_amdgcn_sched_barrier(0); MMAV(vfb, 3); __builtin_amdgcn_sched_barrier(0);
        LOADV(vfb, 5); __builtin_amdgcn_sched_barrier(0); MMAV(vfa, 4); __builtin_amdgcn_sched_barrier(0);
        LOADV(vfa, 6); __builtin_amdgcn_sched_barrier(0); MMAV(vfb, 5); __builtin_amdgcn_sched_barrier(0);
        LOADV(vfb, 7); __builtin_amdgcn_sched_barrier(0); MMAV(vfa, 6); __builtin_amdgcn_sched_barrier(0);
        MMAV(vfb, 7);
#undef LOADV
#undef MMAV
        if (fq == 0) LSEg[(tokb + (size_t)tq) * 4 + h] = m + 0.6931471805599453f * __builtin_amdgcn_logf(l);
        if (k == 0 && tid == 0) *qslot = pulled;
      }
      R = Rn;
    }
}

__device__ __forceinline__ void run_proj(const Frame& F, unsigned char* ws, const bf16_t* WIN, const bf16_t* Hh, const float* ropec, const float* ropes, int tau0, int ntiles) {
    pg8::Gemm gm{Hh, WIN + (size_t)tau0 * 256 * 1024, T, ntiles * 256, 1024}; pg8::StaticOrder S; S.init(T, ntiles * 256, F.G, F.bid);
    EpiProj E{tau0, ws, ropec, ropes};
    pg8::gemm_phase<EpiProj, pg8::StaticOrder, true, true>(F.lds, gm, S, E, F.wave);
}

#define XB_TMO      128
#define XB_XCNT(j)  (256  + 64 * (j))
#define XB_XSUB(j)  (1280 + 64 * (j))
#define XB_XGEN(j)  (2304 + 64 * (j))
#define XB_TOP      3328
#define XB_TOPGEN   3392
#define XCD_BAR_WORDS 3456
#define XB_SPIN_CAP (1u << 18)

__device__ __forceinline__ unsigned xb_ld(unsigned* p)              { return __hip_atomic_load(p, __ATOMIC_RELAXED, __HIP_MEMORY_SCOPE_AGENT); }
__device__ __forceinline__ unsigned xb_add(unsigned* p, unsigned v) { return __hip_atomic_fetch_add(p, v, __ATOMIC_RELAXED, __HIP_MEMORY_SCOPE_AGENT); }
__device__ __forceinline__ unsigned xb_xcc_id() { return (unsigned)__builtin_amdgcn_s_getreg((3 << 11) | 20) & 0xFu; }
#define XB_SPIN(cond, bar) do { unsigned _sp = 0; while (cond) { __builtin_amdgcn_s_sleep(1); \
    if ((++_sp & 255u) == 0u) { if (xb_ld(&(bar)[XB_TMO])) break; if (_sp > XB_SPIN_CAP) { atomicAdd(&(bar)[XB_TMO], 1u); break; } } } } while (0)

struct XcdBarrier {
    unsigned* bar; unsigned x;
    volatile LAS unsigned* st;
};

__device__ __forceinline__ XcdBarrier xcd_barrier_post(unsigned* bar, volatile LAS unsigned* st) {
    XcdBarrier b; b.bar = bar; b.x = xb_xcc_id(); b.st = st;
    if (threadIdx.x == 0) (void)xb_add(&bar[XB_XCNT(b.x)], 1u);
    return b;
}
__device__ __forceinline__ void xcd_barrier_complete(unsigned* bar, unsigned x, unsigned& nloc, unsigned& nx) {
    const unsigned G = gridDim.x * gridDim.y * gridDim.z;
    unsigned sum, cnt, mine, sp = 0u;
    for (;;) {
        sum = 0u; cnt = 0u; mine = 0u;
#pragma unroll
        for (unsigned j = 0; j < 16; ++j) { const unsigned c = xb_ld(&bar[XB_XCNT(j)]); sum += c; cnt += (c > 0u) ? 1u : 0u; mine = (j == x) ? c : mine; }
        if (sum == G) break;
        __builtin_amdgcn_s_sleep(1);
        if ((++sp & 255u) == 0u) { if (xb_ld(&bar[XB_TMO])) break; if (sp > XB_SPIN_CAP) { atomicAdd(&bar[XB_TMO], 1u); break; } }
    }
    nloc = mine > 0u ? mine : 1u; nx = cnt > 0u ? cnt : 1u;
}

__device__ __forceinline__ void xcd_barrier(const XcdBarrier& b, const bool leader_thread) {
    asm volatile("s_waitcnt vmcnt(0)" ::: "memory");
    __syncthreads();
    if (leader_thread) {
        unsigned* bar = b.bar;
        __builtin_amdgcn_s_waitcnt(0);
        unsigned nloc = b.st[0], nx = b.st[1];
        if (nloc == 0u) { xcd_barrier_complete(bar, b.x, nloc, nx); b.st[0] = nloc; b.st[1] = nx; }
        const unsigned old = xb_add(&bar[XB_XSUB(b.x)], 1u);
        const unsigned gen = old / nloc;
        if (old + 1u == (gen + 1u) * nloc) {
            __builtin_amdgcn_fence(__ATOMIC_RELEASE, "agent");
            asm volatile("s_waitcnt vmcnt(0)" ::: "memory");
            const unsigned og = xb_add(&bar[XB_TOP], 1u);
            const unsigned tg = og / nx;
            if (og + 1u == (tg + 1u) * nx) xb_add(&bar[XB_TOPGEN], 1u);
            else XB_SPIN(xb_ld(&bar[XB_TOPGEN]) == tg, bar);
            __builtin_amdgcn_fence(__ATOMIC_ACQUIRE, "agent");
            xb_add(&bar[XB_XGEN(b.x)], 1u);
            asm volatile("s_waitcnt vmcnt(0)" ::: "memory");
        } else {
            XB_SPIN(xb_ld(&bar[XB_XGEN(b.x)]) == gen, bar);
            __builtin_amdgcn_fence(__ATOMIC_ACQUIRE, "agent");
            asm volatile("s_waitcnt vmcnt(0)" ::: "memory");
        }
    }
    __syncthreads();
}

constexpr int COMB_X = 2;
constexpr int CW_BAR = 4096;
constexpr size_t CTL_ZERO_BYTES = 64 * 1024;
constexpr int MISC_OFF = LDS_BYTES - 256;

#define LAUNDER() do { asm volatile("" : "+s"(F.wave), "+s"(F.bid), "+s"(F.G)); F.lane = fresh_lane(); F.tid = F.wave * 64 + F.lane; asm volatile("" : "+s"(ws)); } while (0)
#define GRID_BAR() do { XcdBarrier bb_ = bar; asm volatile("" : "+s"(bb_.bar), "+s"(bb_.x)); xcd_barrier(bb_, (F.wave * 64 + fresh_lane()) == 0); LAUNDER(); } while (0)

__global__ void __launch_bounds__(NTHR, 2) hybrid_fwd(Args args) {
    extern __shared__ __attribute__((aligned(16))) unsigned char lds_raw[];
    Frame F; F.lds = (LAS unsigned char*)lds_raw; F.tid = threadIdx.x; F.lane = F.tid & 63; F.wave = __builtin_amdgcn_readfirstlane(F.tid >> 6); F.G = gridDim.x; F.bid = blockIdx.x;
    unsigned char* ws = args.ws;
    volatile LAS unsigned* MISC = (volatile LAS unsigned*)(F.lds + MISC_OFF);
    if (F.tid < 64) MISC[F.tid] = 0u;
    __syncthreads();
    XcdBarrier bar = xcd_barrier_post((unsigned*)(ws + WS_CTL) + CW_BAR, MISC + 8);

    phase_prologue(F, args);
    __syncthreads(); LAUNDER();
#pragma unroll 1
    for (int layer = 0; layer < 2; ++layer) {
        LAUNDER();
        const float* ropec = (const float*)(ws + WS_ROPEC); const float* ropes = (const float*)(ws + WS_ROPES);
        const bf16_t* WIN = (const bf16_t*)(ws + WS_WIN + layer * WIN_BYTES);
        const bf16_t* Hh = (const bf16_t*)(ws + WS_H);
        if (layer == 0) phase_prep(F, args, 0, args.in[0], nullptr, nullptr, args.in[1]); else phase_prep(F, args, 1, args.in[0], args.out, args.in[11], args.in[1] + 1024);
        GRID_BAR();
        run_proj(F, ws, WIN, Hh, ropec, ropes, 0, 20);
        GRID_BAR();
        phase_attn(F, args, (unsigned*)(ws + WS_CTL) + 8192 + 64 * layer);
        GRID_BAR();
        {
            const int half = F.G >> 1; const bool five = F.bid < half;
            const int nch = five ? COMB_X : 8 - COMB_X, ch0 = five ? F.bid * COMB_X : half * COMB_X + (F.bid - half) * (8 - COMB_X);
            if (F.G == 256) phase_comb_a(F, args, ch0, nch); else phase_comb_a(F, args, (T / 32) * F.bid / F.G, (T / 32) * (F.bid + 1) / F.G - (T / 32) * F.bid / F.G); }
        LAUNDER();
        run_proj(F, ws, WIN, Hh, ropec, ropes, 20, 9);
        GRID_BAR();
        phase_gla_pre(F, args, layer);
        GRID_BAR();
        phase_gla_scan(F, args);
        GRID_BAR();
        run_proj(F, ws, WIN, Hh, ropec, ropes, 29, 12);
        GRID_BAR();
        phase_comb_b(F, args, layer);
        GRID_BAR();
        { pg8::Gemm gm{(const bf16_t*)(ws + X_OF), (const bf16_t*)(ws + WS_WA + layer * 3 * MiB), T, 1024, 1536}; pg8::StaticOrder S; S.init(T, 1024, F.G, F.bid);
          EpiMerge E{(const bf16_t*)(ws + X_GA), (const bf16_t*)(ws + X_GB), (bf16_t*)(ws + WS_H)};
          pg8::gemm_phase<EpiMerge, pg8::StaticOrder, true, true>(F.lds, gm, S, E, F.wave); }
        GRID_BAR();
        { pg8::Gemm gm{(const bf16_t*)(ws + WS_H), (const bf16_t*)(ws + WS_WO + layer * 2 * MiB), T, 1024, 1024}; pg8::StaticOrder S; S.init(T, 1024, F.G, F.bid);
          EpiOut E{(bf16_t*)(ws + X_OUT), (float*)(ws + WS_ROWSS)};
          pg8::gemm_phase<EpiOut, pg8::StaticOrder, true, true>(F.lds, gm, S, E, F.wave); }
        GRID_BAR();
    }
    phase_prep(F, args, 2, args.out, args.out, args.in[11] + 1024, nullptr);
}

extern "C" void kernel_launch(void* const* d_in, const int* in_sizes, int n_in, void* d_out, int out_size, void* d_ws, size_t ws_size, hipStream_t stream) {
    static int grid = 0;
    if (grid == 0) {
        if (n_in != 12 || out_size != T * DM || ws_size < WS_END) { fprintf(stderr, "kernel_launch: unexpected shapes (n_in %d out %d ws %zu)\n", n_in, out_size, ws_size); grid = -1; return; }
        int dev = 0, cus = 0;
        if (hipGetDevice(&dev) != hipSuccess || hipDeviceGetAttribute(&cus, hipDeviceAttributeMultiprocessorCount, dev) != hipSuccess) { grid = -1; return; }
        if (hipFuncSetAttribute((const void*)hybrid_fwd, hipFuncAttributeMaxDynamicSharedMemorySize, LDS_BYTES) != hipSuccess) { grid = -1; return; }
        grid = cus;
    }
    if (grid < 0) return;
    if (hipMemsetAsync((char*)d_ws + WS_CTL, 0, CTL_ZERO_BYTES, stream) != hipSuccess) return;
    Args a{};
    for (int i = 0; i < 12; ++i) a.in[i] = (const float*)d_in[i];
    a.out = (float*)d_out; a.ws = (unsigned char*)d_ws; a.ph_lo = 0; a.ph_hi = 0;
    hipLaunchKernelGGL(hybrid_fwd, dim3(grid), dim3(NTHR), LDS_BYTES, stream, a);
}
```

Measured before the change: 2.621 ms.

## Precombine merge gates, compute RoPE inline, defer SiLU, inline GLA output loop

Several independent changes land together. The projection epilogue now interleaves the g_A/g_B weight columns so one tile holds both gate logits, which lets it store their ratio and sigmoid(g_B). The merge GEMM then loads a single precombined gate buffer instead of two and skips the reciprocals. RoPE cos/sin are now computed with hardware sin/cos instead of being loaded from tables, SiLU on z is moved from the projection epilogue to its consumers, and some stores become nontemporal. The templated GLA output loop is also inlined with a runtime branch, and the s_setprio hint for the heavy waves is dropped. Together these aim to cut memory traffic in the merge and projection epilogues, at the cost of extra transcendental work and some risk of register pressure or precision loss from the gate ratio.

```diff
diff --git a/kernel.hip b/kernel.hip
--- a/kernel.hip
+++ b/kernel.hip
@@ -206,6 +206,7 @@
 }
 __device__ __forceinline__ float wave_sum(float v) { v += __shfl_xor(v, 1); v += __shfl_xor(v, 2); v += __shfl_xor(v, 4); v += __shfl_xor(v, 8); v += __shfl_xor(v, 16); v += __shfl_xor(v, 32); return v; }
 __device__ __forceinline__ float sigmoidf_(float x) { return __builtin_amdgcn_rcpf(1.0f + __builtin_amdgcn_exp2f(-1.4426950408889634f * x)); }
+__device__ __forceinline__ float siluf_(float x) { return x * sigmoidf_(x); }
 
 struct EpiProj {
     static constexpr bool PERM = true, AFTER_DRAIN = false; static constexpr int MIDT = 0;
@@ -215,15 +216,30 @@
         int mode = 0, ldc = 512, colt = 0, dsh = 0; bf16_t* base = nullptr;
         if (tau < 18) { const int g = tau / 6, t = (tau % 6) >> 1, half = tau & 1; colt = half * 256; dsh = 2 * g;
                         base = (bf16_t*)(ws + (t == 0 ? X_QO : (t == 1 ? X_KA : X_VA)) + (size_t)g * 32 * MiB); mode = t < 2 ? 3 : 0; }
-        else if (tau < 20) { base = (bf16_t*)(ws + X_ZA); colt = (tau - 18) * 256; mode = 1; }
+        else if (tau < 20) { base = (bf16_t*)(ws + X_ZA); colt = (tau - 18) * 256; }
         else if (tau < 22) { base = (bf16_t*)(ws + X_GQ); colt = (tau - 20) * 256; }
         else if (tau < 24) { base = (bf16_t*)(ws + X_GK); colt = (tau - 22) * 256; }
         else if (tau < 28) { base = (bf16_t*)(ws + (tau < 26 ? X_GVL : X_GVH)); colt = ((tau - 24) & 1) * 256; }
         else if (tau == 28) { mode = 4; }
-        else if (tau < 33) { base = (bf16_t*)(ws + X_ZB); ldc = 1024; colt = (tau - 29) * 256; mode = 1; }
-        else if (tau < 37) { base = (bf16_t*)(ws + X_GA); ldc = 1024; colt = (tau - 33) * 256; mode = 2; }
-        else { base = (bf16_t*)(ws + X_GB); ldc = 1024; colt = (tau - 37) * 256; mode = 2; }
+        else if (tau < 33) { base = (bf16_t*)(ws + X_ZB); ldc = 1024; colt = (tau - 29) * 256; }
+        else { mode = 5; }
         const int row0 = u.pm * 256 + wr * 64 + fr;
+        if (mode == 5) {
+            bf16_t* Rb = (bf16_t*)(ws + X_GA); bf16_t* Gb = (bf16_t*)(ws + X_GB); const int colg = (tau - 33) * 128 + wc * 32 + 8 * fq;
+#pragma unroll
+            for (int ai = 0; ai < 2; ++ai)
+#pragma unroll
+                for (int m = 0; m < 4; ++m) { const size_t off = (size_t)(row0 + ai * 128 + m * 16) * 1024 + colg;
+                    float r[8], g[8];
+#pragma unroll
+                    for (int j = 0; j < 8; ++j) { const float av = acc[ai][0][m][j >> 2][j & 3], bv = acc[ai][1][m][j >> 2][j & 3];
+                        const float ea = __builtin_amdgcn_exp2f(-1.4426950408889634f * av), eb = fminf(__builtin_amdgcn_exp2f(-1.4426950408889634f * bv), 1e30f);
+                        r[j] = (1.0f + eb) * __builtin_amdgcn_rcpf(1.0f + ea); g[j] = __builtin_amdgcn_rcpf(1.0f + eb); }
+                    u32x4 wr_, wg_; wr_.x = pk2(r[0], r[1]); wr_.y = pk2(r[2], r[3]); wr_.z = pk2(r[4], r[5]); wr_.w = pk2(r[6], r[7]);
+                    wg_.x = pk2(g[0], g[1]); wg_.y = pk2(g[2], g[3]); wg_.z = pk2(g[4], g[5]); wg_.w = pk2(g[6], g[7]);
+                    __builtin_nontemporal_store(wr_, (u32x4*)(Rb + off)); __builtin_nontemporal_store(wg_, (u32x4*)(Gb + off)); }
+            return;
+        }
         if (mode == 4) {
             if (wc == 0) { float* LR = (float*)(ws + WS_LR);
 #pragma unroll
@@ -239,7 +255,10 @@
             f32x4 csv[4], snv[4];
             if (mode == 3 && wc == 0) {
 #pragma unroll
-                for (int m = 0; m < 4; ++m) { const int pos = (row0 + ai * 128 + m * 16) & (SEQ - 1); csv[m] = *(const f32x4*)(ropec + pos * 16 + 4 * fq); snv[m] = *(const f32x4*)(ropes + pos * 16 + 4 * fq); } }
+                for (int m = 0; m < 4; ++m) { const float pos = (float)((row0 + ai * 128 + m * 16) & (SEQ - 1));
+#pragma unroll
+                    for (int j = 0; j < 4; ++j) { const float invr = __builtin_amdgcn_exp2f(-(float)(4 * fq + j) * (18.931568569324174f / 16.0f)) * 0.15915494309189535f;
+                        const float xr = __builtin_amdgcn_fractf(pos * invr); csv[m][j] = __builtin_amdgcn_cosf(xr); snv[m][j] = __builtin_amdgcn_sinf(xr); } } }
 #pragma unroll
             for (int m = 0; m < 4; ++m) { const int row = row0 + ai * 128 + m * 16;
                 const int srow = (row & ~(SEQ - 1)) | (((row & ((1 << dsh) - 1)) << (12 - dsh)) | ((row & (SEQ - 1)) >> dsh));
@@ -258,7 +277,7 @@
                         v0[0] = a[0] * cs[0] - a[1] * sn[0]; v0[1] = a[1] * cs[0] + a[0] * sn[0]; v0[2] = a[2] * cs[1] - a[3] * sn[1]; v0[3] = a[3] * cs[1] + a[2] * sn[1];
                         v1[0] = b[0] * cs[2] - b[1] * sn[2]; v1[1] = b[1] * cs[2] + b[0] * sn[2]; v1[2] = b[2] * cs[3] - b[3] * sn[3]; v1[3] = b[3] * cs[3] + b[2] * sn[3]; }
                     u32x4 w; w.x = pk2(v0[0], v0[1]); w.y = pk2(v0[2], v0[3]); w.z = pk2(v1[0], v1[1]); w.w = pk2(v1[2], v1[3]);
-                    *(u32x4*)(rowp + bj * 128) = w; } } }
+                    __builtin_nontemporal_store(w, (u32x4*)(rowp + bj * 128)); } } }
     }
 };
 struct EpiMerge {
@@ -267,24 +286,19 @@
     __device__ __forceinline__ void mid(f32x4 (&acc)[2][2][4][2], const pg8::Unit& u, int wr, int wc, int fr, int fq) const {
         int row0 = u.pm * 256 + wr * 64 + fr; const int col0 = u.pn * 256 + wc * 32 + 8 * fq;
 #pragma unroll
-        for (int ai = 0; ai < 2; ++ai)
-#pragma unroll
-            for (int mh = 0; mh < 2; ++mh) {
-                asm volatile("" : "+v"(row0));
-                u32x4 ga[2][2], gb[2][2];
-#pragma unroll
-                for (int m2 = 0; m2 < 2; ++m2) { const size_t off = (size_t)(row0 + ai * 128 + (2 * mh + m2) * 16) * 1024 + col0;
-#pragma unroll
-                    for (int bj = 0; bj < 2; ++bj) { ga[m2][bj] = *(const u32x4*)(GA + off + bj * 128); gb[m2][bj] = *(const u32x4*)(GB + off + bj * 128); } }
-#pragma unroll
-                for (int m2 = 0; m2 < 2; ++m2)
-#pragma unroll
-                    for (int bj = 0; bj < 2; ++bj) { const u32x4 a = ga[m2][bj], b = gb[m2][bj]; f32x4& v0 = acc[ai][bj][2 * mh + m2][0]; f32x4& v1 = acc[ai][bj][2 * mh + m2][1];
-                        v0[0] *= bflo(a.x) * __builtin_amdgcn_rcpf(bflo(b.x)); v0[1] *= bfhi(a.x) * __builtin_amdgcn_rcpf(bfhi(b.x));
-                        v0[2] *= bflo(a.y) * __builtin_amdgcn_rcpf(bflo(b.y)); v0[3] *= bfhi(a.y) * __builtin_amdgcn_rcpf(bfhi(b.y));
-                        v1[0] *= bflo(a.z) * __builtin_amdgcn_rcpf(bflo(b.z)); v1[1] *= bfhi(a.z) * __builtin_amdgcn_rcpf(bfhi(b.z));
-                        v1[2] *= bflo(a.w) * __builtin_amdgcn_rcpf(bflo(b.w)); v1[3] *= bfhi(a.w) * __builtin_amdgcn_rcpf(bfhi(b.w)); }
-                asm volatile("" ::: "memory"); }
+        for (int ai = 0; ai < 2; ++ai) {
+            asm volatile("" : "+v"(row0));
+            u32x4 g[4][2];
+#pragma unroll
+            for (int m = 0; m < 4; ++m) { const size_t off = (size_t)(row0 + ai * 128 + m * 16) * 1024 + col0;
+#pragma unroll
+                for (int bj = 0; bj < 2; ++bj) g[m][bj] = *(const u32x4*)(GA + off + bj * 128); }
+#pragma unroll
+            for (int m = 0; m < 4; ++m)
+#pragma unroll
+                for (int bj = 0; bj < 2; ++bj) { const u32x4 a = g[m][bj]; f32x4& v0 = acc[ai][bj][m][0]; f32x4& v1 = acc[ai][bj][m][1];
+                    v0[0] *= bflo(a.x); v0[1] *= bfhi(a.x); v0[2] *= bflo(a.y); v0[3] *= bfhi(a.y); v1[0] *= bflo(a.z); v1[1] *= bfhi(a.z); v1[2] *= bflo(a.w); v1[3] *= bfhi(a.w); }
+            asm volatile("" ::: "memory"); }
     }
     __device__ __forceinline__ void operator()(const f32x4 (&acc)[2][2][4][2], const pg8::Unit& u, int wr, int wc, int fr, int fq) const {
         int row0 = u.pm * 256 + wr * 64 + fr; const int col0 = u.pn * 256 + wc * 32 + 8 * fq;
@@ -340,7 +354,7 @@
     if (tau < 28) return 6144 + (np - 24 * 256);
     if (tau == 28) return c < 32 ? 10240 + c : -1;
     if (tau < 33) return 7168 + (np - 29 * 256);
-    return 8192 + (np - 33 * 256);
+    { const int i = tau - 33; return c < 128 ? 8192 + 128 * i + c : 9216 + 128 * i + (c - 128); }
 }
 template <bool IS_WIN> __device__ __forceinline__ void transpose_item(const float* W, int K, int Nsrc, int Ndst, bf16_t* WT, LAS float* scr, int item, int lane, int ldd = 0, int koff = 0) {
     if (ldd == 0) ldd = K;
@@ -481,95 +495,6 @@
         *(LAS u32x4*)(v2_) = pv[0]; *(LAS u32x4*)(v2_ + 8 * GS_VSTR) = pv[1]; if (lane < 32) *(LAS float*)(nl_ + GS_DEC + (32 * sw + lane) * 4) = pdec; } while (0)
 #define GS_STAGE_VARS() const int ra = 16 * sw + (lane >> 3), ci = (lane & 7) * 16; const unsigned lqk = (unsigned)(ra * 1024 + ci), lv = lqk
 
-template <bool HEAVY>
-__device__ __forceinline__ void gs_out_loop(const Frame& F, const int lane0, const int cb, const int dir, const int sA, const int sB, unsigned char* ob, const int OLD) {
-            float mk[2][4];
-            {   GS_LANE_VARS(); const int sD = HEAVY ? sB : sA, c = 16 * cb + fr;
-#pragma unroll
-                for (int jj = 0; jj < 2; ++jj)
-#pragma unroll
-                    for (int r = 0; r < 4; ++r) { const int j = 32 * sD + 16 * jj + 4 * fq + r; mk[jj][r] = (dir ? (j > c) : (j <= c)) ? 1.f : 0.f; } }
-            u32x2 ow[4] = {{0u, 0u}, {0u, 0u}, {0u, 0u}, {0u, 0u}}; unsigned char* oc = ob;
-            __syncthreads();
-            for (int step = 0; step < 64; ++step) {
-                GS_LANE_VARS();
-                const int chunk = dir ? 63 - step : step;
-                const LAS unsigned char* lds = F.lds + (step & 1) * GS_BUF;
-                const LAS unsigned char* stR = F.lds + GS_ST + (step & 1) * GS_STB;
-                bf16x8 qb[4], stf[4][4], kaA[2][4], kaB[2][4], viA[4], viB[4];
-#pragma unroll
-                for (int ks = 0; ks < 4; ++ks) qb[ks] = *(const LAS bf16x8*)(lds + GS_QD + (16 * cb + fr) * GS_STR + (32 * ks + 8 * fq) * 2);
-#pragma unroll
-                for (int jj = 0; jj < 2; ++jj)
-#pragma unroll
-                    for (int ks = 0; ks < 4; ++ks) kaA[jj][ks] = *(const LAS bf16x8*)(lds + GS_KI + (32 * sA + 16 * jj + fr) * GS_KSTR + (32 * ks + 8 * fq) * 2);
-                if constexpr (HEAVY) {
-#pragma unroll
-                    for (int jj = 0; jj < 2; ++jj)
-#pragma unroll
-                        for (int ks = 0; ks < 4; ++ks) kaB[jj][ks] = *(const LAS bf16x8*)(lds + GS_KI + (32 * sB + 16 * jj + fr) * GS_KSTR + (32 * ks + 8 * fq) * 2);
-                }
-#pragma unroll
-                for (int t = 0; t < 4; ++t)
-#pragma unroll
-                    for (int ks = 0; ks < 4; ++ks) stf[t][ks] = *(const LAS bf16x8*)(stR + (16 * t + fr) * GS_STR + (32 * ks + 8 * fq) * 2);
-                const LAS unsigned char* vb = lds + GS_V + (4 * fq + (fr >> 2)) * GS_VSTR + (4 * (fr & 3)) * 2;
-#pragma unroll
-                for (int t = 0; t < 4; ++t) viA[t] = cat8(trread(vb + (32 * sA) * GS_VSTR + 32 * t), trread(vb + (32 * sA + 16) * GS_VSTR + 32 * t));
-                if constexpr (HEAVY) {
-#pragma unroll
-                    for (int t = 0; t < 4; ++t) viB[t] = cat8(trread(vb + (32 * sB) * GS_VSTR + 32 * t), trread(vb + (32 * sB + 16) * GS_VSTR + 32 * t));
-                }
-                if (step > 0) { const unsigned lo = (unsigned)((16 * cb + fr) * OLD + 4 * fq) * 2u;
-#pragma unroll
-                    for (int t = 0; t < 4; ++t) __builtin_nontemporal_store(ow[t], (u32x2*)(oc + lo + 32 * t)); }
-                f32x4 atA[2] = {(f32x4){0.f, 0.f, 0.f, 0.f}, (f32x4){0.f, 0.f, 0.f, 0.f}}, atB[2] = {(f32x4){0.f, 0.f, 0.f, 0.f}, (f32x4){0.f, 0.f, 0.f, 0.f}};
-#pragma unroll
-                for (int ks = 0; ks < 4; ++ks)
-#pragma unroll
-                    for (int jj = 0; jj < 2; ++jj) atA[jj] = __builtin_amdgcn_mfma_f32_16x16x32_bf16(kaA[jj][ks], qb[ks], atA[jj], 0, 0, 0);
-                if constexpr (HEAVY) {
-#pragma unroll
-                    for (int ks = 0; ks < 4; ++ks)
-#pragma unroll
-                        for (int jj = 0; jj < 2; ++jj) atB[jj] = __builtin_amdgcn_mfma_f32_16x16x32_bf16(kaB[jj][ks], qb[ks], atB[jj], 0, 0, 0);
-                }
-                f32x4 oT[4];
-#pragma unroll
-                for (int t = 0; t < 4; ++t) oT[t] = (f32x4){0.f, 0.f, 0.f, 0.f};
-#pragma unroll
-                for (int ks = 0; ks < 4; ++ks)
-#pragma unroll
-                    for (int t = 0; t < 4; ++t) oT[t] = __builtin_amdgcn_mfma_f32_16x16x32_bf16(stf[t][ks], qb[ks], oT[t], 0, 0, 0);
-                if constexpr (HEAVY) {
-#pragma unroll
-                    for (int jj = 0; jj < 2; ++jj)
-#pragma unroll
-                        for (int r = 0; r < 4; ++r) atB[jj][r] *= mk[jj][r];
-                    const bf16x8 pfA = pack8(atA[0], atA[1]), pfB = pack8(atB[0], atB[1]);
-#pragma unroll
-                    for (int t = 0; t < 4; ++t) oT[t] = __builtin_amdgcn_mfma_f32_16x16x32_bf16(viA[t], pfA, oT[t], 0, 0, 0);
-#pragma unroll
-                    for (int t = 0; t < 4; ++t) oT[t] = __builtin_amdgcn_mfma_f32_16x16x32_bf16(viB[t], pfB, oT[t], 0, 0, 0);
-                } else {
-#pragma unroll
-                    for (int jj = 0; jj < 2; ++jj)
-#pragma unroll
-                        for (int r = 0; r < 4; ++r) atA[jj][r] *= mk[jj][r];
-                    const bf16x8 pfA = pack8(atA[0], atA[1]);
-#pragma unroll
-                    for (int t = 0; t < 4; ++t) oT[t] = __builtin_amdgcn_mfma_f32_16x16x32_bf16(viA[t], pfA, oT[t], 0, 0, 0);
-                }
-#pragma unroll
-                for (int t = 0; t < 4; ++t) { ow[t].x = pk2(oT[t][0], oT[t][1]); ow[t].y = pk2(oT[t][2], oT[t][3]); }
-                oc = ob + (size_t)chunk * 64 * OLD * 2;
-                LDS_BARRIER();
-            }
-            {   GS_LANE_VARS(); const unsigned lo = (unsigned)((16 * cb + fr) * OLD + 4 * fq) * 2u;
-#pragma unroll
-                for (int t = 0; t < 4; ++t) *(u32x2*)(oc + lo + 32 * t) = ow[t]; }
-}
-
 __device__ __forceinline__ void phase_gla_scan(const Frame& F, const Args& a) {
     const int lane0 = F.lane, wid = F.wave;
     for (int u = F.bid; u < 256; u += F.G) {
@@ -586,7 +511,91 @@
             const int cb = wid;
             const int sA = dir ? 1 : 0, sB = 1 - sA;
             const bool both = dir ? (cb <= 1) : (cb >= 2);
-            if (both) { __builtin_amdgcn_s_setprio(2); gs_out_loop<true>(F, lane0, cb, dir, sA, sB, ob, OLD); __builtin_amdgcn_s_setprio(0); } else gs_out_loop<false>(F, lane0, cb, dir, sA, sB, ob, OLD);
+            float mk[2][4];
+            {   GS_LANE_VARS(); const int sD = both ? sB : sA, c = 16 * cb + fr;
+#pragma unroll
+                for (int jj = 0; jj < 2; ++jj)
+#pragma unroll
+                    for (int r = 0; r < 4; ++r) { const int j = 32 * sD + 16 * jj + 4 * fq + r; mk[jj][r] = (dir ? (j > c) : (j <= c)) ? 1.f : 0.f; } }
+            u32x2 ow[4] = {{0u, 0u}, {0u, 0u}, {0u, 0u}, {0u, 0u}}; unsigned char* oc = ob;
+            __syncthreads();
+            for (int step = 0; step < 64; ++step) {
+                GS_LANE_VARS();
+                const int chunk = dir ? 63 - step : step;
+                const LAS unsigned char* lds = F.lds + (step & 1) * GS_BUF;
+                const LAS unsigned char* stR = F.lds + GS_ST + (step & 1) * GS_STB;
+                bf16x8 qb[4], stf[4][4], kaA[2][4], kaB[2][4], viA[4], viB[4];
+#pragma unroll
+                for (int ks = 0; ks < 4; ++ks) qb[ks] = *(const LAS bf16x8*)(lds + GS_QD + (16 * cb + fr) * GS_STR + (32 * ks + 8 * fq) * 2);
+#pragma unroll
+                for (int jj = 0; jj < 2; ++jj)
+#pragma unroll
+                    for (int ks = 0; ks < 4; ++ks) kaA[jj][ks] = *(const LAS bf16x8*)(lds + GS_KI + (32 * sA + 16 * jj + fr) * GS_KSTR + (32 * ks + 8 * fq) * 2);
+                if (both) {
+#pragma unroll
+                    for (int jj = 0; jj < 2; ++jj)
+#pragma unroll
+                        for (int ks = 0; ks < 4; ++ks) kaB[jj][ks] = *(const LAS bf16x8*)(lds + GS_KI + (32 * sB + 16 * jj + fr) * GS_KSTR + (32 * ks + 8 * fq) * 2);
+                }
+#pragma unroll
+                for (int t = 0; t < 4; ++t)
+#pragma unroll
+                    for (int ks = 0; ks < 4; ++ks) stf[t][ks] = *(const LAS bf16x8*)(stR + (16 * t + fr) * GS_STR + (32 * ks + 8 * fq) * 2);
+                const LAS unsigned char* vb = lds + GS_V + (4 * fq + (fr >> 2)) * GS_VSTR + (4 * (fr & 3)) * 2;
+#pragma unroll
+                for (int t = 0; t < 4; ++t) viA[t] = cat8(trread(vb + (32 * sA) * GS_VSTR + 32 * t), trread(vb + (32 * sA + 16) * GS_VSTR + 32 * t));
+                if (both) {
+#pragma unroll
+                    for (int t = 0; t < 4; ++t) viB[t] = cat8(trread(vb + (32 * sB) * GS_VSTR + 32 * t), trread(vb + (32 * sB + 16) * GS_VSTR + 32 * t));
+                }
+                if (step > 0) { const unsigned lo = (unsigned)((16 * cb + fr) * OLD + 4 * fq) * 2u;
+#pragma unroll
+                    for (int t = 0; t < 4; ++t) __builtin_nontemporal_store(ow[t], (u32x2*)(oc + lo + 32 * t)); }
+                f32x4 atA[2] = {(f32x4){0.f, 0.f, 0.f, 0.f}, (f32x4){0.f, 0.f, 0.f, 0.f}}, atB[2] = {(f32x4){0.f, 0.f, 0.f, 0.f}, (f32x4){0.f, 0.f, 0.f, 0.f}};
+#pragma unroll
+                for (int ks = 0; ks < 4; ++ks)
+#pragma unroll
+                    for (int jj = 0; jj < 2; ++jj) atA[jj] = __builtin_amdgcn_mfma_f32_16x16x32_bf16(kaA[jj][ks], qb[ks], atA[jj], 0, 0, 0);
+                if (both) {
+#pragma unroll
+                    for (int ks = 0; ks < 4; ++ks)
+#pragma unroll
+                        for (int jj = 0; jj < 2; ++jj) atB[jj] = __builtin_amdgcn_mfma_f32_16x16x32_bf16(kaB[jj][ks], qb[ks], atB[jj], 0, 0, 0);
+                }
+                f32x4 oT[4];
+#pragma unroll
+                for (int t = 0; t < 4; ++t) oT[t] = (f32x4){0.f, 0.f, 0.f, 0.f};
+#pragma unroll
+                for (int ks = 0; ks < 4; ++ks)
+#pragma unroll
+                    for (int t = 0; t < 4; ++t) oT[t] = __builtin_amdgcn_mfma_f32_16x16x32_bf16(stf[t][ks], qb[ks], oT[t], 0, 0, 0);
+                if (both) {
+#pragma unroll
+                    for (int jj = 0; jj < 2; ++jj)
+#pragma unroll
+                        for (int r = 0; r < 4; ++r) atB[jj][r] *= mk[jj][r];
+                    const bf16x8 pfA = pack8(atA[0], atA[1]), pfB = pack8(atB[0], atB[1]);
+#pragma unroll
+                    for (int t = 0; t < 4; ++t) oT[t] = __builtin_amdgcn_mfma_f32_16x16x32_bf16(viA[t], pfA, oT[t], 0, 0, 0);
+#pragma unroll
+                    for (int t = 0; t < 4; ++t) oT[t] = __builtin_amdgcn_mfma_f32_16x16x32_bf16(viB[t], pfB, oT[t], 0, 0, 0);
+                } else {
+#pragma unroll
+                    for (int jj = 0; jj < 2; ++jj)
+#pragma unroll
+                        for (int r = 0; r < 4; ++r) atA[jj][r] *= mk[jj][r];
+                    const bf16x8 pfA = pack8(atA[0], atA[1]);
+#pragma unroll
+                    for (int t = 0; t < 4; ++t) oT[t] = __builtin_amdgcn_mfma_f32_16x16x32_bf16(viA[t], pfA, oT[t], 0, 0, 0);
+                }
+#pragma unroll
+                for (int t = 0; t < 4; ++t) { ow[t].x = pk2(oT[t][0], oT[t][1]); ow[t].y = pk2(oT[t][2], oT[t][3]); }
+                oc = ob + (size_t)chunk * 64 * OLD * 2;
+                LDS_BARRIER();
+            }
+            {   GS_LANE_VARS(); const unsigned lo = (unsigned)((16 * cb + fr) * OLD + 4 * fq) * 2u;
+#pragma unroll
+                for (int t = 0; t < 4; ++t) *(u32x2*)(oc + lo + 32 * t) = ow[t]; }
         } else {
             const int sw = wid - 4;
             u32x4 pq[4], pk[4], pv[2]; float pdec = 0.f;
@@ -650,8 +659,8 @@
             ss += __shfl_xor(ss, 1); ss += __shfl_xor(ss, 2); ss += __shfl_xor(ss, 4); ss += __shfl_xor(ss, 8); ss += __shfl_xor(ss, 16);
             const float rstd = __builtin_amdgcn_rsqf(ss * (1.0f / 256.0f) + NORM_EPS);
             u32x4 y;
-            y.x = pk2(o[0] * rstd * w0[0] * bflo(z[q].x), o[1] * rstd * w0[1] * bfhi(z[q].x)); y.y = pk2(o[2] * rstd * w0[2] * bflo(z[q].y), o[3] * rstd * w0[3] * bfhi(z[q].y));
-            y.z = pk2(o[4] * rstd * w1[0] * bflo(z[q].z), o[5] * rstd * w1[1] * bfhi(z[q].z)); y.w = pk2(o[6] * rstd * w1[2] * bflo(z[q].w), o[7] * rstd * w1[3] * bfhi(z[q].w));
+            y.x = pk2(o[0] * rstd * w0[0] * siluf_(bflo(z[q].x)), o[1] * rstd * w0[1] * siluf_(bfhi(z[q].x))); y.y = pk2(o[2] * rstd * w0[2] * siluf_(bflo(z[q].y)), o[3] * rstd * w0[3] * siluf_(bfhi(z[q].y)));
+            y.z = pk2(o[4] * rstd * w1[0] * siluf_(bflo(z[q].z)), o[5] * rstd * w1[1] * siluf_(bfhi(z[q].z))); y.w = pk2(o[6] * rstd * w1[2] * siluf_(bflo(z[q].w)), o[7] * rstd * w1[3] * siluf_(bfhi(z[q].w)));
             *(u32x4*)(OF + offf) = y; }
     }
 }
@@ -678,10 +687,10 @@
                 const float inv = __builtin_amdgcn_rcpf(w0 + w1 + w2); w0 *= inv; w1 *= inv; w2 *= inv;
                 const u32x4 p = a0[rr], q = a1[rr], r = a2[rr], zz = z[rr];
                 u32x4 y;
-                y.x = pk2((w0 * bflo(p.x) + w1 * bflo(q.x) + w2 * bflo(r.x)) * bflo(zz.x), (w0 * bfhi(p.x) + w1 * bfhi(q.x) + w2 * bfhi(r.x)) * bfhi(zz.x));
-                y.y = pk2((w0 * bflo(p.y) + w1 * bflo(q.y) + w2 * bflo(r.y)) * bflo(zz.y), (w0 * bfhi(p.y) + w1 * bfhi(q.y) + w2 * bfhi(r.y)) * bfhi(zz.y));
-                y.z = pk2((w0 * bflo(p.z) + w1 * bflo(q.z) + w2 * bflo(r.z)) * bflo(zz.z), (w0 * bfhi(p.z) + w1 * bfhi(q.z) + w2 * bfhi(r.z)) * bfhi(zz.z));
-                y.w = pk2((w0 * bflo(p.w) + w1 * bflo(q.w) + w2 * bflo(r.w)) * bflo(zz.w), (w0 * bfhi(p.w) + w1 * bfhi(q.w) + w2 * bfhi(r.w)) * bfhi(zz.w));
+                y.x = pk2((w0 * bflo(p.x) + w1 * bflo(q.x) + w2 * bflo(r.x)) * siluf_(bflo(zz.x)), (w0 * bfhi(p.x) + w1 * bfhi(q.x) + w2 * bfhi(r.x)) * siluf_(bfhi(zz.x)));
+                y.y = pk2((w0 * bflo(p.y) + w1 * bflo(q.y) + w2 * bflo(r.y)) * siluf_(bflo(zz.y)), (w0 * bfhi(p.y) + w1 * bfhi(q.y) + w2 * bfhi(r.y)) * siluf_(bfhi(zz.y)));
+                y.z = pk2((w0 * bflo(p.z) + w1 * bflo(q.z) + w2 * bflo(r.z)) * siluf_(bflo(zz.z)), (w0 * bfhi(p.z) + w1 * bfhi(q.z) + w2 * bfhi(r.z)) * siluf_(bfhi(zz.z)));
+                y.w = pk2((w0 * bflo(p.w) + w1 * bflo(q.w) + w2 * bflo(r.w)) * siluf_(bflo(zz.w)), (w0 * bfhi(p.w) + w1 * bfhi(q.w) + w2 * bfhi(r.w)) * siluf_(bfhi(zz.w)));
                 *(u32x4*)(YA + (size_t)tok * OF_LD + 8 * F.lane) = y; }
         }
     }
```

Result: no change. 2.588 ms (-1.3%).
